# Optimization experiments

Hardware: AMD Instinct MI355X
Metric: run time of the kernel (lower is better)

Reference implementation:

```python
"""Hybrid bidirectional encoder trunk: DEPTH layers, each = adaLN-modulated pre-RMSNorm parallel-mixer sub-layer
(differential attention with rotary || bidirectional S5 diagonal state space + GLU, merged by per-channel sigmoid gates,
one output projection) followed by an adaLN-modulated pre-RMSNorm ConvFFN sub-layer; final RMSNorm.

Inputs:  x (BATCH, SEQ, D_MODEL) float32, c (BATCH, D_MODEL) float32 conditioning vector, plus per-layer parameters
         stacked along a leading DEPTH axis.
Output:  (BATCH, SEQ, D_MODEL)
"""
import math
import jax, jax.numpy as jnp
from jax import lax

D_MODEL = 1024
BATCH = 8
SEQ = 4096
DEPTH = 2

N_HEADS = 8
HEAD_DIM = 64
ROPE_THETA = 10000.0
Q_BLOCK = 128
SSM_WIDTH = 512
SSM_GROUP = 16
SSM_GROUPS = SSM_WIDTH // SSM_GROUP
SSM_STATE = 64
DT_MIN = 1e-3
DT_MAX = 1e-1
D_FF = 2816
CONV_WIDTH = 3
EPS = 1e-6
SUBLN_EPS = 1e-5

QK_WIDTH = 2 * N_HEADS * HEAD_DIM
V_WIDTH = N_HEADS * 2 * HEAD_DIM
SPLIT_IDX = [QK_WIDTH, 2 * QK_WIDTH, 2 * QK_WIDTH + V_WIDTH,
             2 * QK_WIDTH + V_WIDTH + SSM_WIDTH, 2 * QK_WIDTH + V_WIDTH + SSM_WIDTH + D_MODEL]
IN_WIDTH = 2 * QK_WIDTH + V_WIDTH + SSM_WIDTH + 2 * D_MODEL


def rmsnorm(x, w, eps=EPS):
    xf = x.astype(jnp.float32)
    y = xf * lax.rsqrt(jnp.mean(xf * xf, axis=-1, keepdims=True) + eps)
    return (y * w.astype(jnp.float32)).astype(x.dtype)


def rope_tables(seq):
    half = HEAD_DIM // 2
    inv_freq = ROPE_THETA ** (-jnp.arange(0, half, dtype=jnp.float32) / half)
    ang = jnp.arange(seq, dtype=jnp.float32)[:, None] * inv_freq[None, :]
    return jnp.cos(ang)[:, None, :], jnp.sin(ang)[:, None, :]


def apply_rope(x, cos, sin):
    half = HEAD_DIM // 2
    x1, x2 = x[..., :half], x[..., half:]
    out = jnp.concatenate([x1 * cos - x2 * sin, x2 * cos + x1 * sin], axis=-1)
    return out.astype(x.dtype)


def diff_attention(q, k, v, lam, sub_w, lambda_init):
    B, S = q.shape[0], q.shape[1]
    nb = S // Q_BLOCK
    scale = 1.0 / math.sqrt(HEAD_DIM)
    qb = q.reshape(B, nb, Q_BLOCK, 2 * N_HEADS, HEAD_DIM).transpose(1, 0, 2, 3, 4)

    def attend_block(qblk):
        s = jnp.einsum('bqhd,bkhd->bhqk', qblk, k).astype(jnp.float32) * scale
        p = jax.nn.softmax(s, axis=-1).reshape(B, N_HEADS, 2, Q_BLOCK, S)
        a = p[:, :, 0] - lam * p[:, :, 1]
        return jnp.einsum('bhqk,bkhe->bqhe', a.astype(v.dtype), v)

    o = lax.map(attend_block, qb)
    o = o.transpose(1, 0, 2, 3, 4).reshape(B, S, N_HEADS, 2 * HEAD_DIM)
    o = rmsnorm(o, sub_w, SUBLN_EPS) * (1.0 - lambda_init)
    return o.reshape(B, S, V_WIDTH)


def s5_direction(u, lam_re, lam_im, log_dt, b_re, b_im, c_re, c_im, reverse):
    S = u.shape[0]
    lam_re = lam_re.astype(jnp.float32)
    lam_im = lam_im.astype(jnp.float32)
    dt = jnp.exp(log_dt.astype(jnp.float32))[:, None]
    mag = jnp.exp(lam_re * dt)
    ang = lam_im * dt
    abar_re = mag * jnp.cos(ang)
    abar_im = mag * jnp.sin(ang)
    den = lam_re * lam_re + lam_im * lam_im
    nr = abar_re - 1.0
    ni = abar_im
    f_re = (nr * lam_re + ni * lam_im) / den
    f_im = (ni * lam_re - nr * lam_im) / den
    b_re = b_re.astype(jnp.float32)
    b_im = b_im.astype(jnp.float32)
    bb_re = f_re[..., None] * b_re - f_im[..., None] * b_im
    bb_im = f_re[..., None] * b_im + f_im[..., None] * b_re
    bu_re = jnp.einsum('sbgn,gpn->sbgp', u, bb_re)
    bu_im = jnp.einsum('sbgn,gpn->sbgp', u, bb_im)
    G, P = abar_re.shape
    a_re = jnp.broadcast_to(abar_re[None, None], (S, 1, G, P))
    a_im = jnp.broadcast_to(abar_im[None, None], (S, 1, G, P))

    def combine(e1, e2):
        a1r, a1i, b1r, b1i = e1
        a2r, a2i, b2r, b2i = e2
        return (a2r * a1r - a2i * a1i,
                a2r * a1i + a2i * a1r,
                a2r * b1r - a2i * b1i + b2r,
                a2r * b1i + a2i * b1r + b2i)

    _, _, xr, xi = lax.associative_scan(combine, (a_re, a_im, bu_re, bu_im), axis=0, reverse=reverse)
    return (jnp.einsum('sbgp,gnp->sbgn', xr, c_re.astype(jnp.float32))
            - jnp.einsum('sbgp,gnp->sbgn', xi, c_im.astype(jnp.float32)))


def bidirectional_s5(u, lam_re, lam_im, log_dt, b_re, b_im, c_re, c_im, d_skip):
    B, S, _ = u.shape
    us = u.astype(jnp.float32).transpose(1, 0, 2).reshape(S, B, SSM_GROUPS, SSM_GROUP)
    y_fwd = s5_direction(us, lam_re[0], lam_im[0], log_dt[0], b_re[0], b_im[0], c_re[0], c_im[0], False)
    y_bwd = s5_direction(us, lam_re[1], lam_im[1], log_dt[1], b_re[1], b_im[1], c_re[1], c_im[1], True)
    y = y_fwd + y_bwd + d_skip.astype(jnp.float32).reshape(SSM_GROUPS, SSM_GROUP) * us
    return y.reshape(S, B, SSM_WIDTH).transpose(1, 0, 2).astype(u.dtype)


def depthwise_conv_centred(x, w, b):
    xp = jnp.pad(x, ((0, 0), (1, 1), (0, 0)))
    return xp[:, :-2] * w[0] + xp[:, 1:-1] * w[1] + xp[:, 2:] * w[2] + b


def setup_inputs(seed: int = 0) -> dict:
    key = jax.random.key(seed)
    ks = jax.random.split(key, 32)
    f32 = jnp.float32
    L, G, P, N = DEPTH, SSM_GROUPS, SSM_STATE, SSM_GROUP

    def nrm(k, shape, scale):
        return jax.random.normal(k, shape, f32) * scale

    n_idx = jnp.arange(P, dtype=f32)
    lam_re = -0.5 + 0.01 * jax.random.normal(ks[14], (L, 2, G, P), f32)
    lam_im = math.pi * n_idx + 0.01 * jax.random.normal(ks[15], (L, 2, G, P), f32)
    log_dt = jax.random.uniform(ks[16], (L, 2, G), f32, math.log(DT_MIN), math.log(DT_MAX))
    inv_sqrt2 = 1.0 / math.sqrt(2.0)

    return {
        "x": nrm(ks[0], (BATCH, SEQ, D_MODEL), 1.0),
        "c": nrm(ks[1], (BATCH, D_MODEL), 1.0),
        "norm1_w": 1.0 + nrm(ks[2], (L, D_MODEL), 0.01),
        "norm2_w": 1.0 + nrm(ks[3], (L, D_MODEL), 0.01),
        "ada_w": nrm(ks[4], (L, D_MODEL, 6 * D_MODEL), D_MODEL ** -0.5),
        "ada_b": nrm(ks[5], (L, 6 * D_MODEL), 0.01),
        "w_in": nrm(ks[6], (L, D_MODEL, IN_WIDTH), D_MODEL ** -0.5),
        "lam_q1": nrm(ks[7], (L, HEAD_DIM), 0.1),
        "lam_k1": nrm(ks[8], (L, HEAD_DIM), 0.1),
        "lam_q2": nrm(ks[9], (L, HEAD_DIM), 0.1),
        "lam_k2": nrm(ks[10], (L, HEAD_DIM), 0.1),
        "subln_w": 1.0 + nrm(ks[11], (L, 2 * HEAD_DIM), 0.01),
        "w_attn_out": nrm(ks[12], (L, V_WIDTH, D_MODEL), V_WIDTH ** -0.5),
        "ssm_lam_re": lam_re,
        "ssm_lam_im": lam_im,
        "ssm_log_dt": log_dt,
        "ssm_b_re": nrm(ks[17], (L, 2, G, P, N), N ** -0.5 * inv_sqrt2),
        "ssm_b_im": nrm(ks[18], (L, 2, G, P, N), N ** -0.5 * inv_sqrt2),
        "ssm_c_re": nrm(ks[19], (L, 2, G, N, P), P ** -0.5 * inv_sqrt2),
        "ssm_c_im": nrm(ks[20], (L, 2, G, N, P), P ** -0.5 * inv_sqrt2),
        "ssm_d": nrm(ks[21], (L, SSM_WIDTH), 1.0),
        "w_glu_a": nrm(ks[22], (L, SSM_WIDTH, D_MODEL), SSM_WIDTH ** -0.5),
        "w_glu_b": nrm(ks[23], (L, SSM_WIDTH, D_MODEL), SSM_WIDTH ** -0.5),
        "w_out": nrm(ks[24], (L, D_MODEL, D_MODEL), D_MODEL ** -0.5),
        "w_up": nrm(ks[25], (L, D_MODEL, 2 * D_FF), D_MODEL ** -0.5),
        "conv_w": nrm(ks[26], (L, CONV_WIDTH, 2 * D_FF), CONV_WIDTH ** -0.5),
        "conv_b": nrm(ks[27], (L, 2 * D_FF), 0.01),
        "w_down": nrm(ks[28], (L, D_FF, D_MODEL), D_FF ** -0.5),
        "final_w": 1.0 + nrm(ks[29], (D_MODEL,), 0.01),
    }


def reference(x, c, norm1_w, norm2_w, ada_w, ada_b, w_in, lam_q1, lam_k1, lam_q2, lam_k2, subln_w,
              w_attn_out, ssm_lam_re, ssm_lam_im, ssm_log_dt, ssm_b_re, ssm_b_im, ssm_c_re, ssm_c_im,
              ssm_d, w_glu_a, w_glu_b, w_out, w_up, conv_w, conv_b, w_down, final_w):
    B, S, _ = x.shape
    cos, sin = rope_tables(S)
    c_act = jax.nn.silu(c)
    for l in range(DEPTH):
        lambda_init = 0.8 - 0.6 * math.exp(-0.3 * l)
        mod = c_act @ ada_w[l] + ada_b[l]
        shift1, scale1, gate1, shift2, scale2, gate2 = [m[:, None, :] for m in jnp.split(mod, 6, axis=-1)]

        h = rmsnorm(x, norm1_w[l]) * (1.0 + scale1) + shift1
        proj = h @ w_in[l]
        q, k, v, u, g_attn, g_ssm = jnp.split(proj, SPLIT_IDX, axis=-1)

        q = apply_rope(q.reshape(B, S, 2 * N_HEADS, HEAD_DIM), cos, sin)
        k = apply_rope(k.reshape(B, S, 2 * N_HEADS, HEAD_DIM), cos, sin)
        v = v.reshape(B, S, N_HEADS, 2 * HEAD_DIM)
        lam = (jnp.exp(jnp.sum(lam_q1[l] * lam_k1[l]).astype(jnp.float32))
               - jnp.exp(jnp.sum(lam_q2[l] * lam_k2[l]).astype(jnp.float32)) + lambda_init)
        o_attn = diff_attention(q, k, v, lam, subln_w[l], lambda_init) @ w_attn_out[l]

        y = bidirectional_s5(u, ssm_lam_re[l], ssm_lam_im[l], ssm_log_dt[l], ssm_b_re[l], ssm_b_im[l],
                             ssm_c_re[l], ssm_c_im[l], ssm_d[l])
        y = jax.nn.gelu(y)
        o_ssm = (y @ w_glu_a[l]) * jax.nn.sigmoid(y @ w_glu_b[l])

        merged = jax.nn.sigmoid(g_attn) * o_attn + jax.nn.sigmoid(g_ssm) * o_ssm
        x = x + gate1 * (merged @ w_out[l])

        h = rmsnorm(x, norm2_w[l]) * (1.0 + scale2) + shift2
        up = depthwise_conv_centred(h @ w_up[l], conv_w[l], conv_b[l])
        val, gt = jnp.split(up, 2, axis=-1)
        x = x + gate2 * ((jax.nn.silu(gt) * val) @ w_down[l])
    return rmsnorm(x, final_w)
```

## Files before the change

kernel.hip:

```cpp
#include <hip/hip_runtime.h>
#include <hip/hip_cooperative_groups.h>
#include <cstdio>
#include <cstdint>
namespace cg = cooperative_groups;

#define LAS __attribute__((address_space(3)))
typedef unsigned short bf16_t;
typedef short bf16x8 __attribute__((ext_vector_type(8)));
typedef short s16x4 __attribute__((ext_vector_type(4)));
typedef float f32x2 __attribute__((ext_vector_type(2)));
typedef float f32x4 __attribute__((ext_vector_type(4)));
typedef float f32x16 __attribute__((ext_vector_type(16)));
typedef unsigned u32x2 __attribute__((ext_vector_type(2)));
typedef unsigned u32x4 __attribute__((ext_vector_type(4)));

constexpr int NB = 8, SEQ = 4096, DM = 1024, T = NB * SEQ, DFF = 2816, NUP = 2 * DFF, NWAVES = 8, NTHR = 512;
constexpr int CH = 32, NCH = SEQ / CH, KX = 768;
constexpr size_t MiB = 1u << 20;
constexpr size_t WS_MOD = 1 * MiB, WS_ROPE = 2 * MiB, WS_PW = 3 * MiB, WS_BB = 5 * MiB, WS_KM = 6 * MiB;
constexpr size_t WS_WQKVU = 8 * MiB, WS_WG = 15 * MiB, WS_WAO = 19 * MiB, WS_WGLU = 21 * MiB, WS_WOUT = 23 * MiB, WS_WUP = 25 * MiB, WS_WDOWN = 36 * MiB;
constexpr size_t WS_TMAT = 42 * MiB, WS_EMAT = 66 * MiB, WS_XN = 74 * MiB;
constexpr size_t WS_Q = 138 * MiB, WS_K = 202 * MiB, WS_V = 266 * MiB, WS_UEXT = 330 * MiB, WS_XLOC = 378 * MiB, WS_SCR = 410 * MiB;
constexpr size_t WS_UP = 138 * MiB, WS_ACT = 314 * MiB, WS_END = 490 * MiB;
constexpr int LDS_BYTES = 147456;

struct Params {
    const float* in[29];
    float* out;
    unsigned char* ws;
};
enum { I_X = 0, I_C, I_N1W, I_N2W, I_ADAW, I_ADAB, I_WIN, I_LQ1, I_LK1, I_LQ2, I_LK2, I_SUBW, I_WAO, I_SLRE, I_SLIM, I_SLDT, I_SBRE, I_SBIM, I_SCRE, I_SCIM, I_SD,
       I_WGA, I_WGB, I_WOUT, I_WUP, I_CONVW, I_CONVB, I_WDOWN, I_FINW };

__device__ __forceinline__ unsigned cvt_pk_bf16(float lo, float hi) { unsigned r; asm volatile("v_cvt_pk_bf16_f32 %0, %1, %2" : "=v"(r) : "v"(lo), "v"(hi)); return r; }
__device__ __forceinline__ float bf_lo(unsigned w) { return __uint_as_float(w << 16); }
__device__ __forceinline__ float bf_hi(unsigned w) { return __uint_as_float(w & 0xffff0000u); }
__device__ __forceinline__ float sigmoidf_(float x) { return 1.0f / (1.0f + __expf(-x)); }
__device__ __forceinline__ float gelu_tanh(float x) { const float z = 0.7978845608028654f * (x + 0.044715f * x * x * x); return x / (1.0f + __expf(-2.0f * z)); }
__device__ __forceinline__ float wave_sum(float v) {
#pragma unroll
    for (int o = 1; o < 64; o <<= 1) v += __shfl_xor(v, o);
    return v;
}

namespace pg8 {
constexpr int BM = 256, BK = 64, HALF = 128, HTB = HALF * BK * 2, NXCD = 8, WGM = 8;
__host__ __device__ __forceinline__ int lds_byte(int r, int c) { const int st = (r >> 4) * 2 + (c >> 5), rr = r & 15, cc = c & 31, ob = rr * 64 + cc * 2; return st * 1024 + (ob ^ (((ob >> 9) & 1) << 5)); }
__host__ __device__ __forceinline__ void stage_rc(int b, int& R, int& C) { const int st = b / 1024, sb = b % 1024, swz = sb ^ (((sb >> 9) & 1) << 5); R = (st >> 1) * 16 + swz / 64; C = (st & 1) * 32 + (swz % 64) / 2; }

struct Unit { int pm, pn, grp; };
struct Gemm { const bf16_t* A; const bf16_t* Bt; int lda, ldb, K, nM, nN, ngrp; };
struct Order {
    int nM, nN, ngrp, nwg, G, c;
    __device__ void init(const Gemm& g, int G_, int c_) { nM = g.nM; nN = g.nN; ngrp = g.ngrp; nwg = nM * nN * ngrp; G = G_; c = c_; }
    __device__ bool next(int i, Unit& u) const {
        const long L = (long)i * G + c; if (L >= nwg) return false;
        if (ngrp == 1) {
            int wgid = (int)L; { const int q = nwg / NXCD, r = nwg % NXCD, xcd = wgid % NXCD, off = wgid / NXCD; wgid = (xcd < r ? xcd * (q + 1) : r * (q + 1) + (xcd - r) * q) + off; }
            const int nig = WGM * nN, gid = wgid / nig, fm = gid * WGM, gsz = (nM - fm) < WGM ? (nM - fm) : WGM;
            u.pm = fm + ((wgid % nig) % gsz); u.pn = (wgid % nig) / gsz; u.grp = 0;
        } else {
            const int per = nM * nN; const int w = (int)(L % per); u.grp = (int)(L / per); u.pm = w % nM; u.pn = w / nM;
        }
        return true;
    }
};

struct Epi {
    int mode, layer;
    bf16_t *Q, *Kb, *Vb, *Uext, *Y, *UPh;
    float* xloc; const float* rope; const float* gate; const float* base; float* xout;
    __device__ __forceinline__ void operator()(const f32x4 (&acc)[2][2][4][2], const Unit& u, int wr, int wc, int fr, int fq) const {
        const int colt = u.pn * BM;
#pragma unroll
        for (int ai = 0; ai < 2; ++ai)
#pragma unroll
            for (int m = 0; m < 4; ++m) {
                const int rl = ai * HALF + wr * 64 + m * 16 + fr;
                const int row = u.pm * BM + rl;
#pragma unroll
                for (int bj = 0; bj < 2; ++bj)
#pragma unroll
                    for (int n = 0; n < 2; ++n) {
                        const int cl = bj * HALF + wc * 32 + n * 16 + fq * 4;
                        const f32x4 v = acc[ai][bj][m][n];
                        if (mode == 1) {
                            if (colt < 2048) {
                                bf16_t* dst = colt < 1024 ? Q : Kb; const int cc = (colt & 1023) + cl; const int s = row & (SEQ - 1); const int i = (cc & 63) >> 1;
                                const f32x4 cs = *(const f32x4*)(rope + ((size_t)s * 32 + i) * 2);
                                const float o0 = v[0] * cs[0] - v[1] * cs[1], o1 = v[1] * cs[0] + v[0] * cs[1], o2 = v[2] * cs[2] - v[3] * cs[3], o3 = v[3] * cs[2] + v[2] * cs[3];
                                u32x2 w; w.x = cvt_pk_bf16(o0, o1); w.y = cvt_pk_bf16(o2, o3); *(u32x2*)(dst + (size_t)row * DM + cc) = w;
                            } else if (colt < 3072) {
                                u32x2 w; w.x = cvt_pk_bf16(v[0], v[1]); w.y = cvt_pk_bf16(v[2], v[3]); *(u32x2*)(Vb + (size_t)row * DM + (colt - 2048) + cl) = w;
                            } else {
                                const int uc = colt - 3072 + cl, g = uc >> 4, ni = uc & 15; const int b = row >> 12, s = row & (SEQ - 1), ch = s >> 5, sl = s & 31;
                                u32x2 w; w.x = cvt_pk_bf16(v[0], v[1]); w.y = cvt_pk_bf16(v[2], v[3]);
                                *(u32x2*)(Uext + ((size_t)(g * (NB * NCH) + b * NCH + ch)) * KX + sl * 16 + ni) = w;
                            }
                        } else if (mode == 2) {
                            *(f32x4*)(xloc + ((size_t)(u.grp * (NB * NCH) + row)) * 256 + cl) = v;
                        } else if (mode == 3) {
                            const int b = row >> 7, ch = row & 127; const int nn = colt + cl, t = nn >> 4, no = nn & 15; const size_t tok = (size_t)b * SEQ + ch * CH + t;
                            u32x2 w; w.x = cvt_pk_bf16(gelu_tanh(v[0]), gelu_tanh(v[1])); w.y = cvt_pk_bf16(gelu_tanh(v[2]), gelu_tanh(v[3]));
                            *(u32x2*)(Y + tok * 512 + u.grp * 16 + no) = w;
                        } else if (mode == 4) {
                            bf16_t* dst = colt < 1024 ? Kb : Vb; const int cc = (colt & 1023) + cl;
                            u32x2 w; w.x = cvt_pk_bf16(sigmoidf_(v[0]), sigmoidf_(v[1])); w.y = cvt_pk_bf16(sigmoidf_(v[2]), sigmoidf_(v[3])); *(u32x2*)(dst + (size_t)row * DM + cc) = w;
                        } else if (mode == 5) {
                            if (n == 0) {
                                const f32x4 bv = acc[ai][bj][m][1]; const int cc = u.pn * 128 + bj * 64 + wc * 16 + fq * 4; bf16_t* p = Vb + (size_t)row * DM + cc;
                                const u32x2 sg = *(const u32x2*)p;
                                u32x2 w; w.x = cvt_pk_bf16(v[0] * sigmoidf_(bv[0]) * bf_lo(sg.x), v[1] * sigmoidf_(bv[1]) * bf_hi(sg.x));
                                w.y = cvt_pk_bf16(v[2] * sigmoidf_(bv[2]) * bf_lo(sg.y), v[3] * sigmoidf_(bv[3]) * bf_hi(sg.y)); *(u32x2*)p = w;
                            }
                        } else if (mode == 6) {
                            const int cc = colt + cl; bf16_t* p = Kb + (size_t)row * DM + cc; const u32x2 sg = *(const u32x2*)p; const u32x2 os = *(const u32x2*)(Vb + (size_t)row * DM + cc);
                            u32x2 w; w.x = cvt_pk_bf16(bf_lo(sg.x) * v[0] + bf_lo(os.x), bf_hi(sg.x) * v[1] + bf_hi(os.x)); w.y = cvt_pk_bf16(bf_lo(sg.y) * v[2] + bf_lo(os.y), bf_hi(sg.y) * v[3] + bf_hi(os.y));
                            *(u32x2*)p = w;
                        } else if (mode == 7) {
                            const int cc = colt + cl; const int b = row >> 12; const f32x4 gt = *(const f32x4*)(gate + (size_t)b * 6144 + cc); const size_t off = (size_t)row * DM + cc;
                            const f32x4 bs = *(const f32x4*)(base + off); *(f32x4*)(xout + off) = bs + gt * v;
                        } else {
                            u32x2 w; w.x = cvt_pk_bf16(v[0], v[1]); w.y = cvt_pk_bf16(v[2], v[3]); *(u32x2*)(UPh + (size_t)row * NUP + colt + cl) = w;
                        }
                    }
            }
    }
};

__device__ __forceinline__ void gemm_phase(LAS unsigned char* lds, const Gemm g, const Order& S, const Epi& E) {
    int tid = threadIdx.x; asm volatile("" : "+v"(tid));
    const int wid = __builtin_amdgcn_readfirstlane(tid >> 6), lane = tid & 63, wr = wid >> 2, wc = wid & 3, fr = lane & 15, fq = lane >> 4;
    const int K = g.K, nt = K / BK;
    unsigned voffA[2], voffB[2];
#pragma unroll
    for (int i = 0; i < 2; ++i) { int R, C; stage_rc(tid * 16 + i * 8192, R, C); voffA[i] = (unsigned)(R * g.lda + C) * 2u; voffB[i] = (unsigned)(R * g.ldb + C) * 2u; }
    const size_t kstep = (size_t)(BK * 2);
    const size_t hstepA = (size_t)HALF * g.lda * 2, hstepB = (size_t)HALF * g.ldb * 2;
    const size_t tstepA = 2 * hstepA, tstepB = 2 * hstepB;
    const unsigned ldsw = (unsigned)wid * 1024u;
    const int aoff = lds_byte(wr * 64 + fr, fq * 8), boff = lds_byte(wc * 32 + fr, fq * 8);
#define PG8_SA(b, h) (((b) * 2 + (h)) * HTB)
#define PG8_SB(b, h) ((4 + (b) * 2 + (h)) * HTB)
#define PG8_STAGE(bufoff, gbase, voff) do { _Pragma("unroll") for (int _i = 0; _i < 2; ++_i) \
        __builtin_amdgcn_global_load_lds((const unsigned*)((const char*)(gbase) + (voff)[_i]), (LAS unsigned*)(lds + (bufoff) + ldsw + _i * 8192), 16, 0, 0); } while (0)
#define PG8_LDA(dst, b, h) do { _Pragma("unroll") for (int m = 0; m < 4; ++m) _Pragma("unroll") for (int k = 0; k < 2; ++k) dst[m][k] = *(const LAS bf16x8*)(lds + PG8_SA(b, h) + aoff + m * 2048 + k * 1024); } while (0)
#define PG8_LDB(dst, b, h) do { _Pragma("unroll") for (int n = 0; n < 2; ++n) _Pragma("unroll") for (int k = 0; k < 2; ++k) dst[n][k] = *(const LAS bf16x8*)(lds + PG8_SB(b, h) + boff + n * 2048 + k * 1024); } while (0)
#define PG8_MMA(ai, bj, At, Bt) do { __builtin_amdgcn_s_setprio(1); _Pragma("unroll") for (int m = 0; m < 4; ++m) _Pragma("unroll") for (int n = 0; n < 2; ++n) _Pragma("unroll") for (int k = 0; k < 2; ++k) \
        acc[ai][bj][m][n] = __builtin_amdgcn_mfma_f32_16x16x32_bf16(Bt[n][k], At[m][k], acc[ai][bj][m][n], 0, 0, 0); __builtin_amdgcn_s_setprio(0); } while (0)
#define PG8_WAIT_V(n) asm volatile("s_waitcnt vmcnt(" #n ")" ::: "memory")
#define PG8_WAIT_L(n) asm volatile("s_waitcnt lgkmcnt(" #n ")" ::: "memory")
#define PG8_BAR __builtin_amdgcn_s_barrier()
#define PG8_SCHED __builtin_amdgcn_sched_barrier(0)
    Unit cur, nxt; int ui = 0;
    if (!S.next(0, cur)) return;
    f32x4 acc[2][2][4][2];
#pragma unroll
    for (int a = 0; a < 2; ++a)
#pragma unroll
        for (int b = 0; b < 2; ++b)
#pragma unroll
            for (int m = 0; m < 4; ++m)
#pragma unroll
                for (int n = 0; n < 2; ++n) acc[a][b][m][n] = (f32x4){0.f, 0.f, 0.f, 0.f};
    bf16x8 At[4][2], B0[2][2], B1[2][2];
    const char* cA = (const char*)g.A + (size_t)(cur.grp * g.nM + cur.pm) * tstepA; const char* cB = (const char*)g.Bt + (size_t)(cur.grp * g.nN + cur.pn) * tstepB;
    PG8_STAGE(PG8_SB(0, 0), cB, voffB); PG8_STAGE(PG8_SB(0, 1), cB + hstepB, voffB); PG8_STAGE(PG8_SA(0, 0), cA, voffA); PG8_STAGE(PG8_SA(0, 1), cA + hstepA, voffA);
    if (wr == 1) PG8_BAR;
    PG8_WAIT_V(2); PG8_BAR;
    PG8_STAGE(PG8_SB(1, 0), cB + kstep, voffB); PG8_STAGE(PG8_SA(1, 0), cA + kstep, voffA); PG8_STAGE(PG8_SB(1, 1), cB + hstepB + kstep, voffB);
    PG8_WAIT_V(6); PG8_BAR;
    for (;;) {
        const bool has_next = S.next(ui + 1, nxt);
        const char* nA = has_next ? (const char*)g.A + (size_t)(nxt.grp * g.nM + nxt.pm) * tstepA : cA; const char* nB = has_next ? (const char*)g.Bt + (size_t)(nxt.grp * g.nN + nxt.pn) * tstepB : cB;
        for (int t = 0; t < nt; t += 2) {
            const bool last = (t == nt - 2);
            const char* a1 = cA + (size_t)(t + 1) * kstep;
            const char* a2 = last ? nA : cA + (size_t)(t + 2) * kstep; const char* b2 = last ? nB : cB + (size_t)(t + 2) * kstep;
            const char* a3 = a2 + kstep; const char* b3 = b2 + kstep;
            PG8_LDB(B0, 0, 0); PG8_LDB(B1, 0, 1); PG8_SCHED; PG8_LDA(At, 0, 0); PG8_STAGE(PG8_SA(1, 1), a1 + hstepA, voffA);
            PG8_WAIT_V(8); PG8_WAIT_L(0); PG8_BAR; PG8_MMA(0, 0, At, B0); PG8_MMA(0, 1, At, B1); PG8_BAR; PG8_SCHED;
            PG8_LDA(At, 0, 1); PG8_STAGE(PG8_SB(0, 0), b2, voffB); PG8_STAGE(PG8_SB(0, 1), b2 + hstepB, voffB); PG8_STAGE(PG8_SA(0, 0), a2, voffA);
            PG8_WAIT_V(8); PG8_WAIT_L(0); PG8_BAR; PG8_MMA(1, 0, At, B0); PG8_MMA(1, 1, At, B1); PG8_BAR; PG8_SCHED;
            PG8_LDB(B0, 1, 0); PG8_LDB(B1, 1, 1); PG8_SCHED; PG8_LDA(At, 1, 0); PG8_STAGE(PG8_SA(0, 1), a2 + hstepA, voffA);
            PG8_WAIT_V(8); PG8_WAIT_L(0); PG8_BAR; PG8_MMA(0, 0, At, B0); PG8_MMA(0, 1, At, B1); PG8_BAR; PG8_SCHED;
            PG8_LDA(At, 1, 1); PG8_STAGE(PG8_SB(1, 0), b3, voffB); PG8_STAGE(PG8_SB(1, 1), b3 + hstepB, voffB); PG8_STAGE(PG8_SA(1, 0), a3, voffA);
            PG8_WAIT_V(8); PG8_WAIT_L(0); PG8_BAR; PG8_MMA(1, 0, At, B0); PG8_MMA(1, 1, At, B1); PG8_BAR; PG8_SCHED;
        }
        if (wr == 0) PG8_BAR;
        E(acc, cur, wr, wc, fr, fq);
        if (!has_next) break;
#pragma unroll
        for (int a = 0; a < 2; ++a)
#pragma unroll
            for (int b = 0; b < 2; ++b)
#pragma unroll
                for (int m = 0; m < 4; ++m)
#pragma unroll
                    for (int n = 0; n < 2; ++n) acc[a][b][m][n] = (f32x4){0.f, 0.f, 0.f, 0.f};
        cur = nxt; cA = nA; cB = nB; ++ui;
        if (wr == 1) PG8_BAR;
    }
    PG8_WAIT_V(0);
    PG8_BAR;
#undef PG8_SA
#undef PG8_SB
#undef PG8_STAGE
#undef PG8_LDA
#undef PG8_LDB
#undef PG8_MMA
#undef PG8_WAIT_V
#undef PG8_WAIT_L
#undef PG8_BAR
#undef PG8_SCHED
}
}

namespace att {
constexpr int D = 128, NW = 8, QBLK = 32, KVBLK = 64, LD = DM;
constexpr float SCALE = 0.125f, THR = 8.f;
constexpr size_t SHM_V = KVBLK * D * 2, SHM_K = KVBLK * 64 * 2;
#define KSWZ(row, colB) ((row) * 128 + ((colB) ^ ((((row) >> 1) & 7) << 4)))
#define SBAR() __builtin_amdgcn_sched_barrier(0)
__device__ __forceinline__ int crow(int r, int hi) { return (r & 3) + 8 * (r >> 2) + 4 * hi; }
__device__ __forceinline__ void partialSM(f32x16& p0, f32x16& p1, float& m_reg, float& mn, float& alpha) {
    constexpr float C = SCALE * 1.4426950408889634f;
    float pmax = p0[0];
#pragma unroll
    for (int r = 1; r < 16; ++r) pmax = fmaxf(pmax, p0[r]);
#pragma unroll
    for (int r = 0; r < 16; ++r) pmax = fmaxf(pmax, p1[r]);
    { auto rr = __builtin_amdgcn_permlane32_swap(__float_as_uint(pmax), __float_as_uint(pmax), false, false);
      pmax = fmaxf(__uint_as_float(rr[0]), __uint_as_float(rr[1])); }
    if (__builtin_expect(__all(pmax - m_reg <= THR / SCALE), 1)) { mn = m_reg; alpha = 1.f; }
    else { mn = fmaxf(m_reg, pmax); alpha = __builtin_amdgcn_exp2f((m_reg - mn) * C); m_reg = mn; }
    const float mnC = -mn * C;
#pragma unroll
    for (int r = 0; r < 16; ++r) p0[r] = fmaf(p0[r], C, mnC);
#pragma unroll
    for (int r = 0; r < 16; ++r) p1[r] = fmaf(p1[r], C, mnC);
#pragma unroll
    for (int r = 0; r < 16; ++r) p0[r] = __builtin_amdgcn_exp2f(p0[r]);
}
__device__ __forceinline__ void finishSM(f32x16& p0, f32x16& p1, float alpha, float& l_reg, bf16x8& pa0, bf16x8& pa1, bf16x8& pa2, bf16x8& pa3) {
#pragma unroll
    for (int r = 0; r < 16; ++r) p1[r] = __builtin_amdgcn_exp2f(p1[r]);
    float ps = 0;
#pragma unroll
    for (int r = 0; r < 16; ++r) ps += p0[r];
#pragma unroll
    for (int r = 0; r < 16; ++r) ps += p1[r];
    { auto rr = __builtin_amdgcn_permlane32_swap(__float_as_uint(ps), __float_as_uint(ps), false, false);
      ps = __uint_as_float(rr[0]) + __uint_as_float(rr[1]); }
    l_reg = l_reg * alpha + ps;
#define PK4(P, BASE, OUT) do { unsigned a0 = cvt_pk_bf16(P[BASE + 0], P[BASE + 1]), a1 = cvt_pk_bf16(P[BASE + 2], P[BASE + 3]);   \
    unsigned b0 = cvt_pk_bf16(P[BASE + 4], P[BASE + 5]), b1 = cvt_pk_bf16(P[BASE + 6], P[BASE + 7]);                              \
    auto r0 = __builtin_amdgcn_permlane32_swap(a0, b0, false, false); auto r1 = __builtin_amdgcn_permlane32_swap(a1, b1, false, false); \
    u32x4 w = {r0[0], r1[0], r0[1], r1[1]}; OUT = *reinterpret_cast<bf16x8*>(&w); } while (0)
    PK4(p0, 0, pa0); PK4(p0, 8, pa1); PK4(p1, 0, pa2); PK4(p1, 8, pa3);
#undef PK4
}
__device__ __forceinline__ void qkt(f32x16& p0, f32x16& p1, const char* Ks, const bf16x8* qr, int r32, int hi) {
    p0 = f32x16{}; p1 = f32x16{};
#pragma unroll
    for (int d0 = 0; d0 < 4; ++d0) { const int cb = (d0 * 16 + hi * 8) * 2;
        const bf16x8 b0 = *reinterpret_cast<const bf16x8*>(Ks + KSWZ(r32, cb));
        const bf16x8 b1 = *reinterpret_cast<const bf16x8*>(Ks + KSWZ(32 + r32, cb));
        p0 = __builtin_amdgcn_mfma_f32_32x32x16_bf16(b0, qr[d0], p0, 0, 0, 0);
        p1 = __builtin_amdgcn_mfma_f32_32x32x16_bf16(b1, qr[d0], p1, 0, 0, 0); }
}
__device__ __forceinline__ int v_st(int k, int c) { const int kk = (k & ~0xC) | ((k & 4) << 1) | ((k & 8) >> 1); return ((kk >> 3) * 4 + (c >> 5)) * 512 + ((kk & 7) * 32 + (c & 31)) * 2; }
__device__ __forceinline__ int v_rd_base(int lane) { return ((lane & 3) << 3) | (((lane >> 2) & 3) << 6) | (((lane >> 4) & 1) << 5) | (((lane >> 5) & 1) << 8); }
constexpr int v_rd_off(int d0, int ks, int half) { return d0 * 512 + ks * 4096 + half * 2048; }
template <int OFF> __device__ __forceinline__ s16x4 tr_read(int vb) {
    s16x4 r; asm volatile("ds_read_b64_tr_b16 %0, %1 offset:%2" : "=&v"(r) : "v"(vb), "i"(OFF) : "memory"); return r;
}
template <int D0> __device__ __forceinline__ void pv_one(f32x16& od, int vb, bf16x8 pa0, bf16x8 pa1, bf16x8 pa2, bf16x8 pa3) {
    const s16x4 l0 = tr_read<v_rd_off(D0, 0, 0)>(vb), h0 = tr_read<v_rd_off(D0, 0, 1)>(vb), l1 = tr_read<v_rd_off(D0, 1, 0)>(vb), h1 = tr_read<v_rd_off(D0, 1, 1)>(vb);
    const s16x4 l2 = tr_read<v_rd_off(D0, 2, 0)>(vb), h2 = tr_read<v_rd_off(D0, 2, 1)>(vb), l3 = tr_read<v_rd_off(D0, 3, 0)>(vb), h3 = tr_read<v_rd_off(D0, 3, 1)>(vb);
    asm volatile("s_waitcnt lgkmcnt(0)" ::: "memory"); SBAR();
#define PK(L, H) (bf16x8){L[0], L[1], L[2], L[3], H[0], H[1], H[2], H[3]}
    od = __builtin_amdgcn_mfma_f32_32x32x16_bf16(pa0, PK(l0, h0), od, 0, 0, 0);
    od = __builtin_amdgcn_mfma_f32_32x32x16_bf16(pa1, PK(l1, h1), od, 0, 0, 0);
    od = __builtin_amdgcn_mfma_f32_32x32x16_bf16(pa2, PK(l2, h2), od, 0, 0, 0);
    od = __builtin_amdgcn_mfma_f32_32x32x16_bf16(pa3, PK(l3, h3), od, 0, 0, 0);
#undef PK
}
__device__ __forceinline__ void pv_d0(f32x16* o, int vb, bf16x8 pa0, bf16x8 pa1, bf16x8 pa2, bf16x8 pa3) {
    pv_one<0>(o[0], vb, pa0, pa1, pa2, pa3); pv_one<1>(o[1], vb, pa0, pa1, pa2, pa3); pv_one<2>(o[2], vb, pa0, pa1, pa2, pa3); pv_one<3>(o[3], vb, pa0, pa1, pa2, pa3);
}

__device__ __forceinline__ void attn_pass(const bf16_t* __restrict__ Qb, const bf16_t* __restrict__ Kh, const bf16_t* __restrict__ Vh, f32x16 (&o)[4], float (&rli)[16], char* lds) {
    int tid = threadIdx.x; asm volatile("" : "+v"(tid));
    const int wid = tid >> 6, lane = tid & 63, r32 = lane & 31, hi = lane >> 5;
    char* V_lds = lds; char* K_lds = lds + 2 * SHM_V;
    float* ws = (float*)(lds + 2 * SHM_V + 2 * SHM_K) + wid * 64; float* li_l = ws; float* al_l = ws + 32;
    float m_reg = -1e30f, l_reg = 0; bf16x8 qr[4];
#pragma unroll
    for (int d = 0; d < 4; ++d) o[d] = f32x16{};
    const bf16_t* Qw = Qb + (long)(wid * QBLK + r32) * LD + hi * 8;
#pragma unroll
    for (int d0 = 0; d0 < 4; ++d0) qr[d0] = *reinterpret_cast<const bf16x8*>(Qw + d0 * 16);
    const int sr = tid >> 4, sc = (tid & 15) * 8, vst0 = v_st(sr, sc), vst1 = v_st(32 + sr, sc);
    const int kr = tid >> 3, kc = (tid & 7) * 8, kst = KSWZ(kr, kc * 2);
    const int vb0 = (int)(uintptr_t)V_lds + v_rd_base(lane);
    struct { bf16x8 vs0, vs1, ks0; } sr_[2];
#define SLOAD(i, k0) do { sr_[i].vs0 = *reinterpret_cast<const bf16x8*>(&Vh[(long)((k0) + sr) * LD + sc]); sr_[i].vs1 = *reinterpret_cast<const bf16x8*>(&Vh[(long)((k0) + 32 + sr) * LD + sc]); \
    sr_[i].ks0 = *reinterpret_cast<const bf16x8*>(&Kh[(long)((k0) + kr) * LD + kc]); } while (0)
#define SWRITE(b, i) do { *(bf16x8*)(V_lds + (b) * SHM_V + vst0) = sr_[i].vs0; *(bf16x8*)(V_lds + (b) * SHM_V + vst1) = sr_[i].vs1; *(bf16x8*)(K_lds + (b) * SHM_K + kst) = sr_[i].ks0; } while (0)
#define SWAIT() asm volatile("s_waitcnt vmcnt(3)" ::: "memory")
#define RESC(a) do { if (__any((a) < 1.f)) { if (hi == 0) al_l[r32] = (a); asm volatile("s_waitcnt lgkmcnt(0)" ::: "memory"); \
    _Pragma("unroll") for (int d = 0; d < 4; ++d) _Pragma("unroll") for (int r = 0; r < 16; ++r) o[d][r] *= al_l[crow(r, hi)]; } } while (0)
    f32x16 pA0, pA1, pB0, pB1; float mnA, mnB, alA, alB; bf16x8 pa0, pa1, pa2, pa3; const int NT = SEQ / KVBLK;
    constexpr int SE = 0, SO = 1;
    SLOAD(SE, 0); asm volatile("s_waitcnt vmcnt(0)" ::: "memory"); SWRITE(0, SE); __syncthreads();
    qkt(pA0, pA1, K_lds, qr, r32, hi); partialSM(pA0, pA1, m_reg, mnA, alA);
    SLOAD(SO, KVBLK); SLOAD(SE, 2 * KVBLK);
    SWAIT(); SWRITE(1, SO); __syncthreads();
    for (int j = 1; j + 1 < NT; j += 2) {
        SBAR(); qkt(pB0, pB1, K_lds + SHM_K, qr, r32, hi);
        finishSM(pA0, pA1, alA, l_reg, pa0, pa1, pa2, pa3); SBAR();
        SLOAD(SO, (j + 2) * KVBLK); SBAR();
        pv_d0(o, vb0, pa0, pa1, pa2, pa3); partialSM(pB0, pB1, m_reg, mnB, alB);
        __syncthreads(); SWAIT(); SWRITE(0, SE);
        RESC(alB); __syncthreads();
        SBAR(); qkt(pA0, pA1, K_lds, qr, r32, hi);
        finishSM(pB0, pB1, alB, l_reg, pa0, pa1, pa2, pa3); SBAR();
        if (j + 3 < NT) SLOAD(SE, (j + 3) * KVBLK); SBAR();
        pv_d0(o, vb0 + (int)SHM_V, pa0, pa1, pa2, pa3); partialSM(pA0, pA1, m_reg, mnA, alA);
        __syncthreads(); SWAIT(); SWRITE(1, SO);
        RESC(alA); __syncthreads();
    }
    SBAR(); qkt(pB0, pB1, K_lds + SHM_K, qr, r32, hi);
    finishSM(pA0, pA1, alA, l_reg, pa0, pa1, pa2, pa3); SBAR();
    pv_d0(o, vb0, pa0, pa1, pa2, pa3); partialSM(pB0, pB1, m_reg, mnB, alB);
    __syncthreads(); RESC(alB);
    finishSM(pB0, pB1, alB, l_reg, pa0, pa1, pa2, pa3); SBAR();
    pv_d0(o, vb0 + (int)SHM_V, pa0, pa1, pa2, pa3);
    if (hi == 0) li_l[r32] = l_reg; asm volatile("s_waitcnt lgkmcnt(0)" ::: "memory");
#pragma unroll
    for (int r = 0; r < 16; ++r) rli[r] = __builtin_amdgcn_rcpf(li_l[crow(r, hi)]);
    __syncthreads();
#undef SLOAD
#undef SWRITE
#undef SWAIT
#undef RESC
}

__device__ __forceinline__ void attn_unit(int b, int h, int qb, const bf16_t* Q, const bf16_t* K, const bf16_t* V, bf16_t* O, float* scr, float lam, float onem, const float* subw, char* lds) {
    int tid = threadIdx.x; asm volatile("" : "+v"(tid));
    const int wid = tid >> 6, lane = tid & 63, r32 = lane & 31, hi = lane >> 5;
    const size_t rowbase = (size_t)b * SEQ;
    f32x16 o[4]; float rli[16];
#pragma unroll 1
    for (int pass = 0; pass < 2; ++pass) {
        const int sub = 2 * h + pass;
        attn_pass(Q + (rowbase + (size_t)qb * 256) * LD + sub * 64, K + rowbase * LD + sub * 64, V + rowbase * LD + h * 128, o, rli, lds);
        int t2 = tid; asm volatile("" : "+v"(t2));
        const int lane2 = t2 & 63, r32b = lane2 & 31, hib = lane2 >> 5, wid2 = t2 >> 6;
        float* sp = scr + (size_t)t2 * 64;
        if (pass == 0) {
#pragma unroll
            for (int d0 = 0; d0 < 4; ++d0)
#pragma unroll
                for (int r4 = 0; r4 < 4; ++r4) *(f32x4*)(sp + d0 * 16 + r4 * 4) = (f32x4){o[d0][4 * r4] * rli[4 * r4], o[d0][4 * r4 + 1] * rli[4 * r4 + 1], o[d0][4 * r4 + 2] * rli[4 * r4 + 2], o[d0][4 * r4 + 3] * rli[4 * r4 + 3]};
        } else {
            float ss[16];
#pragma unroll
            for (int r = 0; r < 16; ++r) ss[r] = 0.f;
#pragma unroll
            for (int d0 = 0; d0 < 4; ++d0)
#pragma unroll
                for (int r4 = 0; r4 < 4; ++r4) { const f32x4 o1 = *(const f32x4*)(sp + d0 * 16 + r4 * 4);
#pragma unroll
                    for (int q = 0; q < 4; ++q) { const int r = 4 * r4 + q; const float v = o1[q] - lam * (o[d0][r] * rli[r]); o[d0][r] = v; ss[r] += v * v; } }
#pragma unroll
            for (int r = 0; r < 16; ++r) {
#pragma unroll
                for (int x = 1; x < 32; x <<= 1) ss[r] += __shfl_xor(ss[r], x);
                ss[r] = rsqrtf(ss[r] * (1.0f / 128.0f) + 1e-5f) * onem; }
            bf16_t* Ow = O + (rowbase + (size_t)qb * 256 + wid2 * QBLK + 4 * hib) * LD + h * 128 + r32b;
#pragma unroll
            for (int d0 = 0; d0 < 4; ++d0) { const float sw = subw[d0 * 32 + r32b];
#pragma unroll
                for (int r = 0; r < 16; ++r) { const unsigned w = cvt_pk_bf16(o[d0][r] * ss[r] * sw, 0.f); Ow[(size_t)((r & 3) + 8 * (r >> 2)) * LD + d0 * 32] = (bf16_t)(w & 0xffffu); } }
        }
    }
}
#undef SBAR
}

__device__ __forceinline__ void transpose_item(const float* W, const float* W2, int K, int ldw, int coff, int sel, int ndst, bf16_t* WT, LAS float* scr, int item, int lane) {
    const int nblk = ndst / 32, kb = item / nblk, nb = item % nblk, k0 = 64 * kb, n0 = 32 * nb;
    const int nd = n0 + (lane & 31); int sc = nd + coff; const float* Wp = W;
    if (sel == 1 && nd < 2048) { const int j = nd & 63; sc = (nd & ~63) + (j & 1) * 32 + (j >> 1); }
    if (sel == 2) { sc = (nd >> 5) * 16 + (nd & 15); if ((nd >> 4) & 1) Wp = W2; }
#pragma unroll 8
    for (int i = 0; i < 32; ++i) { const int kk = 2 * i + (lane >> 5); scr[kk * 33 + (lane & 31)] = Wp[(size_t)(k0 + kk) * ldw + sc]; }
    asm volatile("s_waitcnt lgkmcnt(0)" ::: "memory");
    const int c = lane & 7;
#pragma unroll
    for (int j = 0; j < 4; ++j) { const int n = (lane >> 3) + 8 * j; const LAS float* s = scr + (8 * c) * 33 + n;
        u32x4 o; o.x = cvt_pk_bf16(s[0 * 33], s[1 * 33]); o.y = cvt_pk_bf16(s[2 * 33], s[3 * 33]); o.z = cvt_pk_bf16(s[4 * 33], s[5 * 33]); o.w = cvt_pk_bf16(s[6 * 33], s[7 * 33]);
        *(u32x4*)(WT + (size_t)(n0 + n) * K + k0 + 8 * c) = o; }
    asm volatile("s_waitcnt lgkmcnt(0)" ::: "memory");
}

#define XB_TMO      128
#define XB_XCNT(j)  (256  + 64 * (j))
#define XB_XSUB(j)  (1280 + 64 * (j))
#define XB_XGEN(j)  (2304 + 64 * (j))
#define XB_TOP      3328
#define XB_TOPGEN   3392
#define XCD_BAR_WORDS 3456
#define XB_SPIN_CAP (1u << 22)
__device__ __forceinline__ unsigned xb_ld(unsigned* p)              { return __hip_atomic_load(p, __ATOMIC_RELAXED, __HIP_MEMORY_SCOPE_AGENT); }
__device__ __forceinline__ unsigned xb_add(unsigned* p, unsigned v) { return __hip_atomic_fetch_add(p, v, __ATOMIC_RELAXED, __HIP_MEMORY_SCOPE_AGENT); }
__device__ __forceinline__ unsigned xb_xcc_id() { return (unsigned)__builtin_amdgcn_s_getreg((3 << 11) | 20) & 0xFu; }
#define XB_SPIN(cond, bar) do { unsigned _sp = 0; while (cond) { __builtin_amdgcn_s_sleep(1); \
    if ((++_sp & 255u) == 0u) { if (xb_ld(&(bar)[XB_TMO])) break; if (_sp > XB_SPIN_CAP) { atomicAdd(&(bar)[XB_TMO], 1u); break; } } } } while (0)
struct XcdBarrier { unsigned* bar; unsigned x; volatile LAS unsigned* st; };
__device__ __forceinline__ void xcd_barrier_complete(unsigned* bar, unsigned x, unsigned& nloc, unsigned& nx) {
    const unsigned G = gridDim.x * gridDim.y * gridDim.z;
    unsigned sum, cnt, mine, sp = 0u;
    for (;;) {
        sum = 0u; cnt = 0u; mine = 0u;
#pragma unroll
        for (unsigned j = 0; j < 16; ++j) { const unsigned c = xb_ld(&bar[XB_XCNT(j)]); sum += c; cnt += (c > 0u) ? 1u : 0u; mine = (j == x) ? c : mine; }
        if (sum == G) break;
        __builtin_amdgcn_s_sleep(1);
        if ((++sp & 255u) == 0u) { if (xb_ld(&bar[XB_TMO])) break; if (sp > XB_SPIN_CAP) { atomicAdd(&bar[XB_TMO], 1u); break; } }
    }
    nloc = mine > 0u ? mine : 1u; nx = cnt > 0u ? cnt : 1u;
}
__device__ __forceinline__ void xcd_barrier(const XcdBarrier& b) {
    asm volatile("s_waitcnt vmcnt(0)" ::: "memory");
    __syncthreads();
    if (threadIdx.x == 0) {
        unsigned* bar = b.bar;
        __builtin_amdgcn_s_waitcnt(0);
        unsigned nloc = b.st[0], nx = b.st[1];
        if (nloc == 0u) { xcd_barrier_complete(bar, b.x, nloc, nx); b.st[0] = nloc; b.st[1] = nx; }
        const unsigned old = xb_add(&bar[XB_XSUB(b.x)], 1u);
        const unsigned gen = old / nloc;
        if (old + 1u == (gen + 1u) * nloc) {
            __builtin_amdgcn_fence(__ATOMIC_RELEASE, "agent");
            asm volatile("s_waitcnt vmcnt(0)" ::: "memory");
            const unsigned og = xb_add(&bar[XB_TOP], 1u);
            const unsigned tg = og / nx;
            if (og + 1u == (tg + 1u) * nx) xb_add(&bar[XB_TOPGEN], 1u);
            else XB_SPIN(xb_ld(&bar[XB_TOPGEN]) == tg, bar);
            __builtin_amdgcn_fence(__ATOMIC_ACQUIRE, "agent");
            xb_add(&bar[XB_XGEN(b.x)], 1u);
            asm volatile("s_waitcnt vmcnt(0)" ::: "memory");
        } else {
            XB_SPIN(xb_ld(&bar[XB_XGEN(b.x)]) == gen, bar);
            __builtin_amdgcn_fence(__ATOMIC_ACQUIRE, "agent");
            asm volatile("s_waitcnt vmcnt(0)" ::: "memory");
        }
    }
    __syncthreads();
}

__global__ void __launch_bounds__(NTHR, 2) mega(Params P) {
    extern __shared__ __attribute__((aligned(16))) unsigned char lds_raw[];
    cg::grid_group grid = cg::this_grid();
    LAS unsigned char* lds = (LAS unsigned char*)lds_raw;
    const int G = gridDim.x, bx = blockIdx.x; const int vcu = (G % 8 == 0) ? (bx % 8) * (G / 8) + bx / 8 : bx;
    const int NGW = G * NWAVES; const long NGT = (long)G * NTHR;
    float* xo = P.out;
    { unsigned* bw = (unsigned*)P.ws; if (bx == 0) for (int i = threadIdx.x; i < XCD_BAR_WORDS; i += NTHR) __hip_atomic_store(bw + i, 0u, __ATOMIC_RELAXED, __HIP_MEMORY_SCOPE_AGENT);
      if (threadIdx.x < 2) ((volatile LAS unsigned*)(lds + LDS_BYTES - 64))[threadIdx.x] = 0u; }
    __threadfence();
    grid.sync();
    XcdBarrier xbar; xbar.bar = (unsigned*)P.ws; xbar.x = xb_xcc_id(); xbar.st = (volatile LAS unsigned*)(lds + LDS_BYTES - 64);
    if (threadIdx.x == 0) (void)xb_add(&xbar.bar[XB_XCNT(xbar.x)], 1u);
#define GRID_BAR() xcd_barrier(xbar)
#define PH_INIT unsigned char* ws = P.ws; int tid = threadIdx.x; int L = l; asm volatile("" : "+s"(ws), "+v"(tid), "+s"(L)); \
    const int lane = tid & 63, wave = __builtin_amdgcn_readfirstlane(tid >> 6); const int gw = vcu * NWAVES + wave; const long gtid = (long)vcu * NTHR + tid; (void)lane; (void)gw; (void)gtid; \
    float* MOD = (float*)(ws + WS_MOD); float* ROPE = (float*)(ws + WS_ROPE); f32x2* PW = (f32x2*)(ws + WS_PW); f32x2* BB = (f32x2*)(ws + WS_BB); float* KM = (float*)(ws + WS_KM); \
    bf16_t* WQKVU = (bf16_t*)(ws + WS_WQKVU); bf16_t* WG = (bf16_t*)(ws + WS_WG); bf16_t* WAO = (bf16_t*)(ws + WS_WAO); bf16_t* WGLU = (bf16_t*)(ws + WS_WGLU); \
    bf16_t* WOUT = (bf16_t*)(ws + WS_WOUT); bf16_t* WUP = (bf16_t*)(ws + WS_WUP); bf16_t* WDOWN = (bf16_t*)(ws + WS_WDOWN); \
    bf16_t* TMAT = (bf16_t*)(ws + WS_TMAT); bf16_t* EMAT = (bf16_t*)(ws + WS_EMAT); bf16_t* XN = (bf16_t*)(ws + WS_XN); \
    bf16_t* QB = (bf16_t*)(ws + WS_Q); bf16_t* KB = (bf16_t*)(ws + WS_K); bf16_t* VB = (bf16_t*)(ws + WS_V); bf16_t* UEXT = (bf16_t*)(ws + WS_UEXT); \
    float* XLOC = (float*)(ws + WS_XLOC); bf16_t* YB = (bf16_t*)(ws + WS_XLOC); float* SCR = (float*)(ws + WS_SCR); \
    bf16_t* UPH = (bf16_t*)(ws + WS_UP); bf16_t* ACT = (bf16_t*)(ws + WS_ACT); \
    (void)MOD; (void)ROPE; (void)PW; (void)BB; (void)KM; (void)WQKVU; (void)WG; (void)WAO; (void)WGLU; (void)WOUT; (void)WUP; (void)WDOWN; (void)TMAT; (void)EMAT; (void)XN; (void)QB; (void)KB; (void)VB; (void)UEXT; (void)XLOC; (void)YB; (void)SCR; (void)UPH; (void)ACT
#define MAKE_E pg8::Epi E{}; E.layer = L; E.Q = QB; E.Kb = KB; E.Vb = VB; E.Uext = UEXT; E.Y = YB; E.UPh = UPH; E.xloc = XLOC; E.rope = ROPE; E.xout = xo

#define RUN_GEMM(A_, Bt_, lda_, ldb_, K_, nM_, nN_, ngrp_, epi_) do { pg8::Gemm g_{A_, Bt_, lda_, ldb_, K_, nM_, nN_, ngrp_}; pg8::Order S_; S_.init(g_, G, bx); pg8::gemm_phase(lds, g_, S_, epi_); } while (0)

#pragma unroll 1
    for (int l = 0; l < 2; ++l) {
        const float lambda_init = (l == 0) ? 0.2f : 0.35550906759f;
        {
            PH_INIT;
            LAS float* scr = (LAS float*)(lds + wave * 16384);
            const int I1 = 16 * 112, I2 = 16 * 64, I3 = 16 * 32, I4 = 8 * 64, I5 = 16 * 32, I6 = 16 * 176, I7 = 44 * 32, NI = I1 + I2 + I3 + I4 + I5 + I6 + I7;
            const float* win = P.in[I_WIN] + (size_t)L * DM * 5632;
            for (int it = gw; it < NI; it += NGW) {
                int r = it;
                if (r < I1) { transpose_item(win, nullptr, 1024, 5632, 0, 1, 3584, WQKVU, scr, r, lane); continue; } r -= I1;
                if (r < I2) { transpose_item(win, nullptr, 1024, 5632, 3584, 0, 2048, WG, scr, r, lane); continue; } r -= I2;
                if (r < I3) { transpose_item(P.in[I_WAO] + (size_t)L * DM * DM, nullptr, 1024, 1024, 0, 0, 1024, WAO, scr, r, lane); continue; } r -= I3;
                if (r < I4) { transpose_item(P.in[I_WGA] + (size_t)L * 512 * DM, P.in[I_WGB] + (size_t)L * 512 * DM, 512, 1024, 0, 2, 2048, WGLU, scr, r, lane); continue; } r -= I4;
                if (r < I5) { transpose_item(P.in[I_WOUT] + (size_t)L * DM * DM, nullptr, 1024, 1024, 0, 0, 1024, WOUT, scr, r, lane); continue; } r -= I5;
                if (r < I6) { transpose_item(P.in[I_WUP] + (size_t)L * DM * NUP, nullptr, 1024, NUP, 0, 0, NUP, WUP, scr, r, lane); continue; } r -= I6;
                transpose_item(P.in[I_WDOWN] + (size_t)L * DFF * DM, nullptr, DFF, 1024, 0, 0, 1024, WDOWN, scr, r, lane);
            }
            for (long i = gtid; i < 2 * 32 * 33 * 64; i += NGT) {
                const int p = (int)(i & 63); const int tau = (int)((i >> 6) % 33); const int dg = (int)(i / (64 * 33));
                const size_t li = ((size_t)L * 64 + dg) * 64 + p; const float lr = P.in[I_SLRE][li], lim = P.in[I_SLIM][li]; const float dt = expf(P.in[I_SLDT][L * 64 + dg]);
                const float mag = expf(lr * dt * (float)tau), ang = (lim * dt) * (float)tau;
                PW[i] = (f32x2){mag * cosf(ang), mag * sinf(ang)};
            }
            for (long i = gtid; i < 2 * 32 * 64 * 16; i += NGT) {
                const int p = (int)((i >> 4) & 63); const int dg = (int)(i >> 10);
                const size_t li = ((size_t)L * 64 + dg) * 64 + p; const float lr = P.in[I_SLRE][li], lim = P.in[I_SLIM][li]; const float dt = expf(P.in[I_SLDT][L * 64 + dg]);
                const float mag = expf(lr * dt), ang = lim * dt; const float ar = mag * cosf(ang), ai = mag * sinf(ang);
                const float den = lr * lr + lim * lim, nr = ar - 1.0f, ni_ = ai;
                const float fre = (nr * lr + ni_ * lim) / den, fim = (ni_ * lr - nr * lim) / den;
                const size_t bi = (size_t)L * 2 * 32 * 64 * 16 + i; const float br = P.in[I_SBRE][bi], bim = P.in[I_SBIM][bi];
                BB[i] = (f32x2){fre * br - fim * bim, fre * bim + fim * br};
            }
            if (L == 0) {
                for (long i = gtid; i < SEQ * 32; i += NGT) { const int s = (int)(i >> 5), f = (int)(i & 31);
                    const float inv = powf(10000.0f, -(float)f / 32.0f); const float ang = (float)s * inv; ROPE[2 * i] = cosf(ang); ROPE[2 * i + 1] = sinf(ang); }
                LAS float* cact = (LAS float*)lds; LAS float* red = (LAS float*)(lds + 32768);
                __syncthreads();
                for (int it = bx; it < 192; it += G) {
                    const int ll = it / 96, j0 = (it % 96) * 64;
                    for (int i = tid; i < NB * DM; i += NTHR) { const float cv = P.in[I_C][i]; cact[i] = cv / (1.0f + expf(-cv)); }
                    __syncthreads();
                    float a[NB];
#pragma unroll
                    for (int b = 0; b < NB; ++b) a[b] = 0.f;
                    const float* aw = P.in[I_ADAW] + (size_t)ll * DM * 6144 + j0 + lane;
                    for (int k = wave * 128; k < wave * 128 + 128; ++k) { const float wv = aw[(size_t)k * 6144];
#pragma unroll
                        for (int b = 0; b < NB; ++b) a[b] += cact[b * DM + k] * wv; }
#pragma unroll
                    for (int b = 0; b < NB; ++b) red[(wave * NB + b) * 64 + lane] = a[b];
                    __syncthreads();
                    { const int b = tid >> 6; float s = P.in[I_ADAB][ll * 6144 + j0 + lane];
#pragma unroll
                      for (int w = 0; w < NWAVES; ++w) s += red[(w * NB + b) * 64 + lane];
                      MOD[((size_t)ll * NB + b) * 6144 + j0 + lane] = s; }
                    __syncthreads();
                }
            }
        }
        GRID_BAR();
        {
            PH_INIT;
            const float* xin = (L == 0) ? P.in[I_X] : xo; const float* nw = P.in[I_N1W] + L * DM;
            for (int m = gw; m < T; m += NGW) {
                const int b = m >> 12; const f32x4* xr = (const f32x4*)(xin + (size_t)m * DM) + lane; f32x4 v[4]; float s = 0.f;
#pragma unroll
                for (int j = 0; j < 4; ++j) { v[j] = xr[64 * j]; s += (v[j][0] * v[j][0] + v[j][1] * v[j][1]) + (v[j][2] * v[j][2] + v[j][3] * v[j][3]); }
                const float r = rsqrtf(wave_sum(s) * (1.0f / DM) + 1e-6f);
                const float* md = MOD + ((size_t)L * NB + b) * 6144;
#pragma unroll
                for (int j = 0; j < 4; ++j) { const int col = lane * 4 + 256 * j; const f32x4 w4 = *(const f32x4*)(nw + col), sh = *(const f32x4*)(md + col), sc = *(const f32x4*)(md + 1024 + col);
                    const f32x4 hv = v[j] * r * w4 * (sc + 1.0f) + sh; u32x2 w; w.x = cvt_pk_bf16(hv[0], hv[1]); w.y = cvt_pk_bf16(hv[2], hv[3]); *(u32x2*)(XN + (size_t)m * DM + col) = w; }
            }
            for (long i = gtid; i < 2 * 32 * 32 * 256; i += NGT) {
                const int ni = (int)(i & 15), no = (int)((i >> 4) & 15), tau = (int)((i >> 8) & 31), dg = (int)(i >> 13);
                const float* cre = P.in[I_SCRE] + (((size_t)L * 64 + dg) * 16 + no) * 64; const float* cim = P.in[I_SCIM] + (((size_t)L * 64 + dg) * 16 + no) * 64;
                const f32x2* pw = PW + ((size_t)dg * 33 + tau) * 64; const f32x2* bb = BB + (size_t)dg * 1024 + ni; float acc = 0.f;
                for (int p = 0; p < 64; ++p) { const f32x2 w = pw[p], bv = bb[p * 16]; const float cr = cre[p], ci = cim[p]; const float zr = cr * w.x - ci * w.y, zi = cr * w.y + ci * w.x; acc += zr * bv.x - zi * bv.y; }
                KM[i] = acc;
            }
            for (long i = gtid; i < 32 * 256 * 64; i += NGT) {
                const int k8 = (int)(i & 63), n = (int)((i >> 6) & 255), g = (int)(i >> 14); const int dir = n >> 7, ri = (n >> 6) & 1, p = n & 63; const int s = k8 >> 1, ni0 = (k8 & 1) * 8;
                const int e = dir == 0 ? (CH - 1 - s) : s; const f32x2 w = PW[((size_t)(dir * 32 + g) * 33 + e) * 64 + p]; const f32x2* bb = BB + ((size_t)(dir * 32 + g) * 64 + p) * 16 + ni0;
                float o[8];
#pragma unroll
                for (int q = 0; q < 8; ++q) { const f32x2 bv = bb[q]; o[q] = ri == 0 ? (w.x * bv.x - w.y * bv.y) : (w.x * bv.y + w.y * bv.x); }
                u32x4 ov; ov.x = cvt_pk_bf16(o[0], o[1]); ov.y = cvt_pk_bf16(o[2], o[3]); ov.z = cvt_pk_bf16(o[4], o[5]); ov.w = cvt_pk_bf16(o[6], o[7]);
                *(u32x4*)(EMAT + ((size_t)g * 256 + n) * 512 + k8 * 8) = ov;
            }
            for (long i = gtid; i < 32 * 512 * 32; i += NGT) {
                const int c8 = (int)(i & 31), n = (int)((i >> 5) & 511), g = (int)(i >> 14); const int t = n >> 4, no = n & 15; const int dir = c8 >> 4, ri = (c8 >> 3) & 1, p0 = (c8 & 7) * 8;
                const int e = dir == 0 ? (t + 1) : (CH - t); const f32x2* pw = PW + ((size_t)(dir * 32 + g) * 33 + e) * 64 + p0;
                const float* cre = P.in[I_SCRE] + ((((size_t)L * 2 + dir) * 32 + g) * 16 + no) * 64 + p0; const float* cim = P.in[I_SCIM] + ((((size_t)L * 2 + dir) * 32 + g) * 16 + no) * 64 + p0;
                float o[8];
#pragma unroll
                for (int q = 0; q < 8; ++q) { const f32x2 w = pw[q]; const float cr = cre[q], ci = cim[q]; o[q] = ri == 0 ? (cr * w.x - ci * w.y) : -(cr * w.y + ci * w.x); }
                u32x4 ov; ov.x = cvt_pk_bf16(o[0], o[1]); ov.y = cvt_pk_bf16(o[2], o[3]); ov.z = cvt_pk_bf16(o[4], o[5]); ov.w = cvt_pk_bf16(o[6], o[7]);
                *(u32x4*)(TMAT + ((size_t)g * 512 + n) * KX + 512 + c8 * 8) = ov;
            }
        }
        GRID_BAR();
        { PH_INIT; MAKE_E; E.mode = 1; RUN_GEMM(XN, WQKVU, 1024, 1024, 1024, 128, 14, 1, E); }
        GRID_BAR();
        { PH_INIT; MAKE_E; E.mode = 2; RUN_GEMM(UEXT, EMAT, KX, 512, 512, 4, 1, 32, E); }
        {
            PH_INIT;
            const float* dsk = P.in[I_SD] + L * 512;
            for (long i = gtid; i < 32 * 512 * 64; i += NGT) {
                const int k8 = (int)(i & 63), n = (int)((i >> 6) & 511), g = (int)(i >> 15); const int t = n >> 4, no = n & 15, s = k8 >> 1, ni0 = (k8 & 1) * 8;
                float o[8];
                if (t != s) { const int dir = t > s ? 0 : 1, tau = t > s ? t - s : s - t; const float* km = KM + ((((size_t)(dir * 32 + g)) * 32 + tau) * 16 + no) * 16 + ni0;
#pragma unroll
                    for (int q = 0; q < 8; ++q) o[q] = km[q];
                } else { const float* k0 = KM + (((size_t)(g) * 32) * 16 + no) * 16 + ni0; const float* k1 = KM + (((size_t)(32 + g) * 32) * 16 + no) * 16 + ni0;
#pragma unroll
                    for (int q = 0; q < 8; ++q) o[q] = k0[q] + k1[q] + ((ni0 + q) == no ? dsk[g * 16 + no] : 0.f);
                }
                u32x4 ov; ov.x = cvt_pk_bf16(o[0], o[1]); ov.y = cvt_pk_bf16(o[2], o[3]); ov.z = cvt_pk_bf16(o[4], o[5]); ov.w = cvt_pk_bf16(o[6], o[7]);
                *(u32x4*)(TMAT + ((size_t)g * 512 + n) * KX + k8 * 8) = ov;
            }
        }
        GRID_BAR();
        {
            PH_INIT;
            const long i = gtid;
            if (i < 32 * NB * 2 * 64) {
                const int p = (int)(i & 63), dir = (int)((i >> 6) & 1), b = (int)((i >> 7) & 7), g = (int)(i >> 10);
                const f32x2 al = PW[((size_t)(dir * 32 + g) * 33 + CH) * 64 + p];
                float xr = 0.f, xi = 0.f;
                const float* xl = XLOC + ((size_t)g * (NB * NCH) + b * NCH) * 256 + dir * 128 + p;
                bf16_t* ue = UEXT + ((size_t)g * (NB * NCH) + b * NCH) * KX + 512 + dir * 128 + p;
#pragma unroll 4
                for (int cc = 0; cc < NCH; ++cc) {
                    const int c = dir == 0 ? cc : NCH - 1 - cc;
                    const float lr = xl[(size_t)c * 256], li = xl[(size_t)c * 256 + 64];
                    ue[(size_t)c * KX] = (bf16_t)(cvt_pk_bf16(xr, 0.f) & 0xffffu); ue[(size_t)c * KX + 64] = (bf16_t)(cvt_pk_bf16(xi, 0.f) & 0xffffu);
                    const float nr = al.x * xr - al.y * xi + lr, nim = al.x * xi + al.y * xr + li; xr = nr; xi = nim;
                }
            }
        }
        GRID_BAR();
        {
            PH_INIT;
            float s1 = wave_sum(P.in[I_LQ1][L * 64 + lane] * P.in[I_LK1][L * 64 + lane]), s2 = wave_sum(P.in[I_LQ2][L * 64 + lane] * P.in[I_LK2][L * 64 + lane]);
            const float lam = expf(s1) - expf(s2) + lambda_init;
            for (int i = 0; i < 4; ++i) { const int u = i * G + vcu; if (u >= 1024) break; const int bh = u >> 4, qb = u & 15;
                att::attn_unit(bh >> 3, bh & 7, qb, QB, KB, VB, QB, SCR + (size_t)bx * 32768, lam, 1.0f - lambda_init, P.in[I_SUBW] + L * 128, (char*)lds_raw); }
            __syncthreads();
        }
        { PH_INIT; MAKE_E; E.mode = 3; RUN_GEMM(UEXT, TMAT, KX, KX, KX, 4, 2, 32, E); }
        GRID_BAR();
        { PH_INIT; MAKE_E; E.mode = 4; RUN_GEMM(XN, WG, 1024, 1024, 1024, 128, 8, 1, E); }
        GRID_BAR();
        { PH_INIT; MAKE_E; E.mode = 5; RUN_GEMM(YB, WGLU, 512, 512, 512, 128, 8, 1, E); }
        GRID_BAR();
        { PH_INIT; MAKE_E; E.mode = 6; RUN_GEMM(QB, WAO, 1024, 1024, 1024, 128, 4, 1, E); }
        GRID_BAR();
        { PH_INIT; MAKE_E; E.mode = 7; E.gate = MOD + (size_t)L * NB * 6144 + 2048; E.base = (L == 0) ? P.in[I_X] : xo; RUN_GEMM(KB, WOUT, 1024, 1024, 1024, 128, 4, 1, E); }
        GRID_BAR();
        {
            PH_INIT;
            const float* nw = P.in[I_N2W] + L * DM;
            for (int m = gw; m < T; m += NGW) {
                const int b = m >> 12; const f32x4* xr = (const f32x4*)(xo + (size_t)m * DM) + lane; f32x4 v[4]; float s = 0.f;
#pragma unroll
                for (int j = 0; j < 4; ++j) { v[j] = xr[64 * j]; s += (v[j][0] * v[j][0] + v[j][1] * v[j][1]) + (v[j][2] * v[j][2] + v[j][3] * v[j][3]); }
                const float r = rsqrtf(wave_sum(s) * (1.0f / DM) + 1e-6f);
                const float* md = MOD + ((size_t)L * NB + b) * 6144 + 3072;
#pragma unroll
                for (int j = 0; j < 4; ++j) { const int col = lane * 4 + 256 * j; const f32x4 w4 = *(const f32x4*)(nw + col), sh = *(const f32x4*)(md + col), sc = *(const f32x4*)(md + 1024 + col);
                    const f32x4 hv = v[j] * r * w4 * (sc + 1.0f) + sh; u32x2 w; w.x = cvt_pk_bf16(hv[0], hv[1]); w.y = cvt_pk_bf16(hv[2], hv[3]); *(u32x2*)(XN + (size_t)m * DM + col) = w; }
            }
        }
        GRID_BAR();
#pragma unroll 1
        for (int hf = 0; hf < 2; ++hf) {
            { PH_INIT; MAKE_E; E.mode = 8; RUN_GEMM(XN + (size_t)hf * 16384 * DM, WUP, 1024, 1024, 1024, 64, 22, 1, E); }
            GRID_BAR();
            {
                PH_INIT;
                const float* cw = P.in[I_CONVW] + (size_t)L * 3 * NUP; const float* cb = P.in[I_CONVB] + (size_t)L * NUP;
                for (long it = gtid; it < 1024L * 352; it += NGT) {
                    const int rb = (int)(it / 352), jc = (int)(it % 352), j = jc * 8, r0 = rb * 16;
                    float wv[3][8], wg[3][8], bv[8], bg[8];
#pragma unroll
                    for (int k = 0; k < 3; ++k)
#pragma unroll
                        for (int q = 0; q < 8; ++q) { wv[k][q] = cw[k * NUP + j + q]; wg[k][q] = cw[k * NUP + DFF + j + q]; }
#pragma unroll
                    for (int q = 0; q < 8; ++q) { bv[q] = cb[j + q]; bg[q] = cb[DFF + j + q]; }
                    u32x4 pv_, pg_, cv_, cg_, nv_, ng_;
                    const u32x4 z4 = (u32x4){0u, 0u, 0u, 0u};
                    if ((r0 & (SEQ - 1)) != 0) { pv_ = *(const u32x4*)(UPH + (size_t)(r0 - 1) * NUP + j); pg_ = *(const u32x4*)(UPH + (size_t)(r0 - 1) * NUP + DFF + j); } else { pv_ = z4; pg_ = z4; }
                    cv_ = *(const u32x4*)(UPH + (size_t)r0 * NUP + j); cg_ = *(const u32x4*)(UPH + (size_t)r0 * NUP + DFF + j);
#pragma unroll 1
                    for (int r = r0; r < r0 + 16; ++r) {
                        if (((r + 1) & (SEQ - 1)) != 0) { nv_ = *(const u32x4*)(UPH + (size_t)(r + 1) * NUP + j); ng_ = *(const u32x4*)(UPH + (size_t)(r + 1) * NUP + DFF + j); } else { nv_ = z4; ng_ = z4; }
                        float o[8];
#pragma unroll
                        for (int q2 = 0; q2 < 4; ++q2) {
                            const float v0 = wv[0][2 * q2] * bf_lo(pv_[q2]) + wv[1][2 * q2] * bf_lo(cv_[q2]) + wv[2][2 * q2] * bf_lo(nv_[q2]) + bv[2 * q2];
                            const float v1 = wv[0][2 * q2 + 1] * bf_hi(pv_[q2]) + wv[1][2 * q2 + 1] * bf_hi(cv_[q2]) + wv[2][2 * q2 + 1] * bf_hi(nv_[q2]) + bv[2 * q2 + 1];
                            const float g0 = wg[0][2 * q2] * bf_lo(pg_[q2]) + wg[1][2 * q2] * bf_lo(cg_[q2]) + wg[2][2 * q2] * bf_lo(ng_[q2]) + bg[2 * q2];
                            const float g1 = wg[0][2 * q2 + 1] * bf_hi(pg_[q2]) + wg[1][2 * q2 + 1] * bf_hi(cg_[q2]) + wg[2][2 * q2 + 1] * bf_hi(ng_[q2]) + bg[2 * q2 + 1];
                            o[2 * q2] = g0 * sigmoidf_(g0) * v0; o[2 * q2 + 1] = g1 * sigmoidf_(g1) * v1;
                        }
                        u32x4 ov; ov.x = cvt_pk_bf16(o[0], o[1]); ov.y = cvt_pk_bf16(o[2], o[3]); ov.z = cvt_pk_bf16(o[4], o[5]); ov.w = cvt_pk_bf16(o[6], o[7]);
                        *(u32x4*)(ACT + ((size_t)hf * 16384 + r) * DFF + j) = ov;
                        pv_ = cv_; pg_ = cg_; cv_ = nv_; cg_ = ng_;
                    }
                }
            }
            GRID_BAR();
        }
        { PH_INIT; MAKE_E; E.mode = 7; E.gate = MOD + (size_t)L * NB * 6144 + 5120; E.base = xo; RUN_GEMM(ACT, WDOWN, DFF, DFF, DFF, 128, 4, 1, E); }
        GRID_BAR();
    }
    {
        const int l = 2;
        PH_INIT;
        const float* nw = P.in[I_FINW];
        for (int m = gw; m < T; m += NGW) {
            f32x4* xr = (f32x4*)(xo + (size_t)m * DM) + lane; f32x4 v[4]; float s = 0.f;
#pragma unroll
            for (int j = 0; j < 4; ++j) { v[j] = xr[64 * j]; s += (v[j][0] * v[j][0] + v[j][1] * v[j][1]) + (v[j][2] * v[j][2] + v[j][3] * v[j][3]); }
            const float r = rsqrtf(wave_sum(s) * (1.0f / DM) + 1e-6f);
#pragma unroll
            for (int j = 0; j < 4; ++j) { const f32x4 w4 = *(const f32x4*)(nw + lane * 4 + 256 * j); xr[64 * j] = v[j] * r * w4; }
        }
    }
}

extern "C" void kernel_launch(void* const* d_in, const int* in_sizes, int n_in, void* d_out, int out_size, void* d_ws, size_t ws_size, hipStream_t stream) {
    static int grid = 0;
    if (grid == 0) {
        if (n_in != 29 || out_size != T * DM || ws_size < WS_END) { fprintf(stderr, "kernel_launch: unexpected shapes n_in %d out %d ws %zu (need %zu)\n", n_in, out_size, ws_size, (size_t)WS_END); grid = -1; return; }
        int dev = 0, cus = 0, per_cu = 0;
        (void)hipGetDevice(&dev); (void)hipDeviceGetAttribute(&cus, hipDeviceAttributeMultiprocessorCount, dev);
        if (hipFuncSetAttribute((const void*)mega, hipFuncAttributeMaxDynamicSharedMemorySize, LDS_BYTES) != hipSuccess) { fprintf(stderr, "kernel_launch: hipFuncSetAttribute failed\n"); grid = -1; return; }
        (void)hipOccupancyMaxActiveBlocksPerMultiprocessor(&per_cu, (const void*)mega, NTHR, LDS_BYTES);
        if (per_cu < 1) { fprintf(stderr, "kernel_launch: occupancy query says %d blocks per CU\n", per_cu); per_cu = 1; }
        (void)hipGetLastError();
        grid = cus;
    }
    if (grid < 0) return;
    Params p{};
    for (int i = 0; i < 29; ++i) p.in[i] = (const float*)d_in[i];
    p.out = (float*)d_out; p.ws = (unsigned char*)d_ws;
    void* args[] = {&p};
    hipError_t e = hipLaunchCooperativeKernel((const void*)mega, dim3(grid), dim3(NTHR), args, LDS_BYTES, stream);
    if (e != hipSuccess) fprintf(stderr, "cooperative launch failed: %s (grid %d)\n", hipGetErrorString(e), grid);
}
```

Measured before the change: 5.976 ms.

## Use a fixed per-row softmax bound from key norms; restructure norms and conv loops

```diff
diff --git a/kernel.hip b/kernel.hip
--- a/kernel.hip
+++ b/kernel.hip
@@ -17,7 +17,7 @@
 constexpr int NB = 8, SEQ = 4096, DM = 1024, T = NB * SEQ, DFF = 2816, NUP = 2 * DFF, NWAVES = 8, NTHR = 512;
 constexpr int CH = 32, NCH = SEQ / CH, KX = 768;
 constexpr size_t MiB = 1u << 20;
-constexpr size_t WS_MOD = 1 * MiB, WS_ROPE = 2 * MiB, WS_PW = 3 * MiB, WS_BB = 5 * MiB, WS_KM = 6 * MiB;
+constexpr size_t WS_KMAX = 64 * 1024, WS_MOD = 1 * MiB, WS_ROPE = 2 * MiB, WS_PW = 3 * MiB, WS_BB = 5 * MiB, WS_KM = 6 * MiB;
 constexpr size_t WS_WQKVU = 8 * MiB, WS_WG = 15 * MiB, WS_WAO = 19 * MiB, WS_WGLU = 21 * MiB, WS_WOUT = 23 * MiB, WS_WUP = 25 * MiB, WS_WDOWN = 36 * MiB;
 constexpr size_t WS_TMAT = 42 * MiB, WS_EMAT = 66 * MiB, WS_XN = 74 * MiB;
 constexpr size_t WS_Q = 138 * MiB, WS_K = 202 * MiB, WS_V = 266 * MiB, WS_UEXT = 330 * MiB, WS_XLOC = 378 * MiB, WS_SCR = 410 * MiB;
@@ -37,9 +37,10 @@
 __device__ __forceinline__ float bf_hi(unsigned w) { return __uint_as_float(w & 0xffff0000u); }
 __device__ __forceinline__ float sigmoidf_(float x) { return 1.0f / (1.0f + __expf(-x)); }
 __device__ __forceinline__ float gelu_tanh(float x) { const float z = 0.7978845608028654f * (x + 0.044715f * x * x * x); return x / (1.0f + __expf(-2.0f * z)); }
-__device__ __forceinline__ float wave_sum(float v) {
-#pragma unroll
-    for (int o = 1; o < 64; o <<= 1) v += __shfl_xor(v, o);
+__device__ __forceinline__ float shfl_xor_l(float v, int x, int lane) { return __uint_as_float((unsigned)__builtin_amdgcn_ds_bpermute((lane ^ x) << 2, (int)__float_as_uint(v))); }
+__device__ __forceinline__ float wave_sum(float v, int lane) {
+#pragma unroll
+    for (int o = 1; o < 64; o <<= 1) v += shfl_xor_l(v, o, lane);
     return v;
 }
 
@@ -223,18 +224,8 @@
 #define KSWZ(row, colB) ((row) * 128 + ((colB) ^ ((((row) >> 1) & 7) << 4)))
 #define SBAR() __builtin_amdgcn_sched_barrier(0)
 __device__ __forceinline__ int crow(int r, int hi) { return (r & 3) + 8 * (r >> 2) + 4 * hi; }
-__device__ __forceinline__ void partialSM(f32x16& p0, f32x16& p1, float& m_reg, float& mn, float& alpha) {
+__device__ __forceinline__ void partialSM(f32x16& p0, f32x16& p1, float mnC) {
     constexpr float C = SCALE * 1.4426950408889634f;
-    float pmax = p0[0];
-#pragma unroll
-    for (int r = 1; r < 16; ++r) pmax = fmaxf(pmax, p0[r]);
-#pragma unroll
-    for (int r = 0; r < 16; ++r) pmax = fmaxf(pmax, p1[r]);
-    { auto rr = __builtin_amdgcn_permlane32_swap(__float_as_uint(pmax), __float_as_uint(pmax), false, false);
-      pmax = fmaxf(__uint_as_float(rr[0]), __uint_as_float(rr[1])); }
-    if (__builtin_expect(__all(pmax - m_reg <= THR / SCALE), 1)) { mn = m_reg; alpha = 1.f; }
-    else { mn = fmaxf(m_reg, pmax); alpha = __builtin_amdgcn_exp2f((m_reg - mn) * C); m_reg = mn; }
-    const float mnC = -mn * C;
 #pragma unroll
     for (int r = 0; r < 16; ++r) p0[r] = fmaf(p0[r], C, mnC);
 #pragma unroll
@@ -242,7 +233,7 @@
 #pragma unroll
     for (int r = 0; r < 16; ++r) p0[r] = __builtin_amdgcn_exp2f(p0[r]);
 }
-__device__ __forceinline__ void finishSM(f32x16& p0, f32x16& p1, float alpha, float& l_reg, bf16x8& pa0, bf16x8& pa1, bf16x8& pa2, bf16x8& pa3) {
+__device__ __forceinline__ void finishSM(f32x16& p0, f32x16& p1, float& l_reg, bf16x8& pa0, bf16x8& pa1, bf16x8& pa2, bf16x8& pa3) {
 #pragma unroll
     for (int r = 0; r < 16; ++r) p1[r] = __builtin_amdgcn_exp2f(p1[r]);
     float ps = 0;
@@ -250,9 +241,7 @@
     for (int r = 0; r < 16; ++r) ps += p0[r];
 #pragma unroll
     for (int r = 0; r < 16; ++r) ps += p1[r];
-    { auto rr = __builtin_amdgcn_permlane32_swap(__float_as_uint(ps), __float_as_uint(ps), false, false);
-      ps = __uint_as_float(rr[0]) + __uint_as_float(rr[1]); }
-    l_reg = l_reg * alpha + ps;
+    l_reg += ps;
 #define PK4(P, BASE, OUT) do { unsigned a0 = cvt_pk_bf16(P[BASE + 0], P[BASE + 1]), a1 = cvt_pk_bf16(P[BASE + 2], P[BASE + 3]);   \
     unsigned b0 = cvt_pk_bf16(P[BASE + 4], P[BASE + 5]), b1 = cvt_pk_bf16(P[BASE + 6], P[BASE + 7]);                              \
     auto r0 = __builtin_amdgcn_permlane32_swap(a0, b0, false, false); auto r1 = __builtin_amdgcn_permlane32_swap(a1, b1, false, false); \
@@ -290,17 +279,26 @@
     pv_one<0>(o[0], vb, pa0, pa1, pa2, pa3); pv_one<1>(o[1], vb, pa0, pa1, pa2, pa3); pv_one<2>(o[2], vb, pa0, pa1, pa2, pa3); pv_one<3>(o[3], vb, pa0, pa1, pa2, pa3);
 }
 
-__device__ __forceinline__ void attn_pass(const bf16_t* __restrict__ Qb, const bf16_t* __restrict__ Kh, const bf16_t* __restrict__ Vh, f32x16 (&o)[4], float (&rli)[16], char* lds) {
+__device__ __forceinline__ void attn_pass(const bf16_t* __restrict__ Qb, const bf16_t* __restrict__ Kh, const bf16_t* __restrict__ Vh, float kmax2, f32x16 (&o)[4], float (&rli)[16], char* lds) {
     int tid = threadIdx.x; asm volatile("" : "+v"(tid));
     const int wid = tid >> 6, lane = tid & 63, r32 = lane & 31, hi = lane >> 5;
     char* V_lds = lds; char* K_lds = lds + 2 * SHM_V;
-    float* ws = (float*)(lds + 2 * SHM_V + 2 * SHM_K) + wid * 64; float* li_l = ws; float* al_l = ws + 32;
-    float m_reg = -1e30f, l_reg = 0; bf16x8 qr[4];
+    float* ws = (float*)(lds + 2 * SHM_V + 2 * SHM_K) + wid * 64; float* li_l = ws;
+    float l_reg = 0; bf16x8 qr[4];
 #pragma unroll
     for (int d = 0; d < 4; ++d) o[d] = f32x16{};
     const bf16_t* Qw = Qb + (long)(wid * QBLK + r32) * LD + hi * 8;
 #pragma unroll
     for (int d0 = 0; d0 < 4; ++d0) qr[d0] = *reinterpret_cast<const bf16x8*>(Qw + d0 * 16);
+    float mnC;
+    { float qs = 0.f;
+#pragma unroll
+      for (int d0 = 0; d0 < 4; ++d0)
+#pragma unroll
+          for (int e = 0; e < 8; ++e) { const float qv = __uint_as_float(((unsigned)(unsigned short)qr[d0][e]) << 16); qs += qv * qv; }
+      auto rr = __builtin_amdgcn_permlane32_swap(__float_as_uint(qs), __float_as_uint(qs), false, false);
+      qs = __uint_as_float(rr[0]) + __uint_as_float(rr[1]);
+      mnC = -fminf(sqrtf(qs * kmax2) * SCALE, 60.0f) * 1.4426950408889634f; }
     const int sr = tid >> 4, sc = (tid & 15) * 8, vst0 = v_st(sr, sc), vst1 = v_st(32 + sr, sc);
     const int kr = tid >> 3, kc = (tid & 7) * 8, kst = KSWZ(kr, kc * 2);
     const int vb0 = (int)(uintptr_t)V_lds + v_rd_base(lane);
@@ -309,34 +307,33 @@
     sr_[i].ks0 = *reinterpret_cast<const bf16x8*>(&Kh[(long)((k0) + kr) * LD + kc]); } while (0)
 #define SWRITE(b, i) do { *(bf16x8*)(V_lds + (b) * SHM_V + vst0) = sr_[i].vs0; *(bf16x8*)(V_lds + (b) * SHM_V + vst1) = sr_[i].vs1; *(bf16x8*)(K_lds + (b) * SHM_K + kst) = sr_[i].ks0; } while (0)
 #define SWAIT() asm volatile("s_waitcnt vmcnt(3)" ::: "memory")
-#define RESC(a) do { if (__any((a) < 1.f)) { if (hi == 0) al_l[r32] = (a); asm volatile("s_waitcnt lgkmcnt(0)" ::: "memory"); \
-    _Pragma("unroll") for (int d = 0; d < 4; ++d) _Pragma("unroll") for (int r = 0; r < 16; ++r) o[d][r] *= al_l[crow(r, hi)]; } } while (0)
-    f32x16 pA0, pA1, pB0, pB1; float mnA, mnB, alA, alB; bf16x8 pa0, pa1, pa2, pa3; const int NT = SEQ / KVBLK;
+    f32x16 pA0, pA1, pB0, pB1; bf16x8 pa0, pa1, pa2, pa3; const int NT = SEQ / KVBLK;
     constexpr int SE = 0, SO = 1;
     SLOAD(SE, 0); asm volatile("s_waitcnt vmcnt(0)" ::: "memory"); SWRITE(0, SE); __syncthreads();
-    qkt(pA0, pA1, K_lds, qr, r32, hi); partialSM(pA0, pA1, m_reg, mnA, alA);
+    qkt(pA0, pA1, K_lds, qr, r32, hi); partialSM(pA0, pA1, mnC);
     SLOAD(SO, KVBLK); SLOAD(SE, 2 * KVBLK);
     SWAIT(); SWRITE(1, SO); __syncthreads();
     for (int j = 1; j + 1 < NT; j += 2) {
         SBAR(); qkt(pB0, pB1, K_lds + SHM_K, qr, r32, hi);
-        finishSM(pA0, pA1, alA, l_reg, pa0, pa1, pa2, pa3); SBAR();
+        finishSM(pA0, pA1, l_reg, pa0, pa1, pa2, pa3); SBAR();
         SLOAD(SO, (j + 2) * KVBLK); SBAR();
-        pv_d0(o, vb0, pa0, pa1, pa2, pa3); partialSM(pB0, pB1, m_reg, mnB, alB);
+        pv_d0(o, vb0, pa0, pa1, pa2, pa3); partialSM(pB0, pB1, mnC);
         __syncthreads(); SWAIT(); SWRITE(0, SE);
-        RESC(alB); __syncthreads();
+        __syncthreads();
         SBAR(); qkt(pA0, pA1, K_lds, qr, r32, hi);
-        finishSM(pB0, pB1, alB, l_reg, pa0, pa1, pa2, pa3); SBAR();
+        finishSM(pB0, pB1, l_reg, pa0, pa1, pa2, pa3); SBAR();
         if (j + 3 < NT) SLOAD(SE, (j + 3) * KVBLK); SBAR();
-        pv_d0(o, vb0 + (int)SHM_V, pa0, pa1, pa2, pa3); partialSM(pA0, pA1, m_reg, mnA, alA);
+        pv_d0(o, vb0 + (int)SHM_V, pa0, pa1, pa2, pa3); partialSM(pA0, pA1, mnC);
         __syncthreads(); SWAIT(); SWRITE(1, SO);
-        RESC(alA); __syncthreads();
+        __syncthreads();
     }
     SBAR(); qkt(pB0, pB1, K_lds + SHM_K, qr, r32, hi);
-    finishSM(pA0, pA1, alA, l_reg, pa0, pa1, pa2, pa3); SBAR();
-    pv_d0(o, vb0, pa0, pa1, pa2, pa3); partialSM(pB0, pB1, m_reg, mnB, alB);
-    __syncthreads(); RESC(alB);
-    finishSM(pB0, pB1, alB, l_reg, pa0, pa1, pa2, pa3); SBAR();
+    finishSM(pA0, pA1, l_reg, pa0, pa1, pa2, pa3); SBAR();
+    pv_d0(o, vb0, pa0, pa1, pa2, pa3); partialSM(pB0, pB1, mnC);
+    __syncthreads();
+    finishSM(pB0, pB1, l_reg, pa0, pa1, pa2, pa3); SBAR();
     pv_d0(o, vb0 + (int)SHM_V, pa0, pa1, pa2, pa3);
+    { auto rr = __builtin_amdgcn_permlane32_swap(__float_as_uint(l_reg), __float_as_uint(l_reg), false, false); l_reg = __uint_as_float(rr[0]) + __uint_as_float(rr[1]); }
     if (hi == 0) li_l[r32] = l_reg; asm volatile("s_waitcnt lgkmcnt(0)" ::: "memory");
 #pragma unroll
     for (int r = 0; r < 16; ++r) rli[r] = __builtin_amdgcn_rcpf(li_l[crow(r, hi)]);
@@ -344,18 +341,18 @@
 #undef SLOAD
 #undef SWRITE
 #undef SWAIT
-#undef RESC
-}
-
-__device__ __forceinline__ void attn_unit(int b, int h, int qb, const bf16_t* Q, const bf16_t* K, const bf16_t* V, bf16_t* O, float* scr, float lam, float onem, const float* subw, char* lds) {
+}
+
+__device__ __forceinline__ void attn_unit(int b, int h, int qb, const bf16_t* Q, const bf16_t* K, const bf16_t* V, bf16_t* O, float* scr, const unsigned* kmax2, float lam, float onem, const float* subw, char* lds) {
     int tid = threadIdx.x; asm volatile("" : "+v"(tid));
     const int wid = tid >> 6, lane = tid & 63, r32 = lane & 31, hi = lane >> 5;
+    asm volatile("" : "+s"(Q), "+s"(K), "+s"(V), "+s"(O), "+s"(scr), "+s"(kmax2), "+s"(subw));
     const size_t rowbase = (size_t)b * SEQ;
     f32x16 o[4]; float rli[16];
 #pragma unroll 1
     for (int pass = 0; pass < 2; ++pass) {
         const int sub = 2 * h + pass;
-        attn_pass(Q + (rowbase + (size_t)qb * 256) * LD + sub * 64, K + rowbase * LD + sub * 64, V + rowbase * LD + h * 128, o, rli, lds);
+        attn_pass(Q + (rowbase + (size_t)qb * 256) * LD + sub * 64, K + rowbase * LD + sub * 64, V + rowbase * LD + h * 128, __uint_as_float(kmax2[b * 16 + sub]), o, rli, lds);
         int t2 = tid; asm volatile("" : "+v"(t2));
         const int lane2 = t2 & 63, r32b = lane2 & 31, hib = lane2 >> 5, wid2 = t2 >> 6;
         float* sp = scr + (size_t)t2 * 64;
@@ -377,7 +374,7 @@
 #pragma unroll
             for (int r = 0; r < 16; ++r) {
 #pragma unroll
-                for (int x = 1; x < 32; x <<= 1) ss[r] += __shfl_xor(ss[r], x);
+                for (int x = 1; x < 32; x <<= 1) ss[r] += shfl_xor_l(ss[r], x, lane2);
                 ss[r] = rsqrtf(ss[r] * (1.0f / 128.0f) + 1e-5f) * onem; }
             bf16_t* Ow = O + (rowbase + (size_t)qb * 256 + wid2 * QBLK + 4 * hib) * LD + h * 128 + r32b;
 #pragma unroll
@@ -404,6 +401,31 @@
         u32x4 o; o.x = cvt_pk_bf16(s[0 * 33], s[1 * 33]); o.y = cvt_pk_bf16(s[2 * 33], s[3 * 33]); o.z = cvt_pk_bf16(s[4 * 33], s[5 * 33]); o.w = cvt_pk_bf16(s[6 * 33], s[7 * 33]);
         *(u32x4*)(WT + (size_t)(n0 + n) * K + k0 + 8 * c) = o; }
     asm volatile("s_waitcnt lgkmcnt(0)" ::: "memory");
+}
+
+__device__ __forceinline__ void norm_rows(const float* xin, const float* nw, const float* mod_l, int mod_off, bf16_t* XN, float* fout, int gw, int NGW, int lane) {
+    for (int m0 = gw; m0 < T; m0 += 2 * NGW) {
+        const int m1 = m0 + NGW;
+        const bool has1 = m1 < T; const int m1c = has1 ? m1 : m0;
+        const f32x4* x0 = (const f32x4*)(xin + (size_t)m0 * DM) + lane; const f32x4* x1 = (const f32x4*)(xin + (size_t)m1c * DM) + lane;
+        f32x4 v[2][4]; float s0 = 0.f, s1 = 0.f;
+#pragma unroll
+        for (int j = 0; j < 4; ++j) { v[0][j] = x0[64 * j]; v[1][j] = x1[64 * j]; }
+#pragma unroll
+        for (int j = 0; j < 4; ++j) { s0 += (v[0][j][0] * v[0][j][0] + v[0][j][1] * v[0][j][1]) + (v[0][j][2] * v[0][j][2] + v[0][j][3] * v[0][j][3]);
+                                      s1 += (v[1][j][0] * v[1][j][0] + v[1][j][1] * v[1][j][1]) + (v[1][j][2] * v[1][j][2] + v[1][j][3] * v[1][j][3]); }
+        const float r0 = rsqrtf(wave_sum(s0, lane) * (1.0f / DM) + 1e-6f), r1 = rsqrtf(wave_sum(s1, lane) * (1.0f / DM) + 1e-6f);
+#pragma unroll
+        for (int k = 0; k < 2; ++k) {
+            if (k == 1 && !has1) break;
+            const int m = k == 0 ? m0 : m1; const float r = k == 0 ? r0 : r1;
+#pragma unroll
+            for (int j = 0; j < 4; ++j) { const int col = lane * 4 + 256 * j; const f32x4 w4 = *(const f32x4*)(nw + col);
+                if (mod_l) { const float* md = mod_l + (size_t)(m >> 12) * 6144 + mod_off; const f32x4 sh = *(const f32x4*)(md + col), sc = *(const f32x4*)(md + 1024 + col);
+                    const f32x4 hv = v[k][j] * r * w4 * (sc + 1.0f) + sh; u32x2 w; w.x = cvt_pk_bf16(hv[0], hv[1]); w.y = cvt_pk_bf16(hv[2], hv[3]); *(u32x2*)(XN + (size_t)m * DM + col) = w; }
+                else *(f32x4*)(fout + (size_t)m * DM + col) = v[k][j] * r * w4; }
+        }
+    }
 }
 
 #define XB_TMO      128
@@ -466,17 +488,17 @@
     extern __shared__ __attribute__((aligned(16))) unsigned char lds_raw[];
     cg::grid_group grid = cg::this_grid();
     LAS unsigned char* lds = (LAS unsigned char*)lds_raw;
-    const int G = gridDim.x, bx = blockIdx.x; const int vcu = (G % 8 == 0) ? (bx % 8) * (G / 8) + bx / 8 : bx;
-    const int NGW = G * NWAVES; const long NGT = (long)G * NTHR;
+    const int G0 = gridDim.x, bx0 = blockIdx.x;
     float* xo = P.out;
-    { unsigned* bw = (unsigned*)P.ws; if (bx == 0) for (int i = threadIdx.x; i < XCD_BAR_WORDS; i += NTHR) __hip_atomic_store(bw + i, 0u, __ATOMIC_RELAXED, __HIP_MEMORY_SCOPE_AGENT);
+    { unsigned* bw = (unsigned*)P.ws; if (bx0 == 0) for (int i = threadIdx.x; i < XCD_BAR_WORDS; i += NTHR) __hip_atomic_store(bw + i, 0u, __ATOMIC_RELAXED, __HIP_MEMORY_SCOPE_AGENT);
       if (threadIdx.x < 2) ((volatile LAS unsigned*)(lds + LDS_BYTES - 64))[threadIdx.x] = 0u; }
     __threadfence();
     grid.sync();
     XcdBarrier xbar; xbar.bar = (unsigned*)P.ws; xbar.x = xb_xcc_id(); xbar.st = (volatile LAS unsigned*)(lds + LDS_BYTES - 64);
     if (threadIdx.x == 0) (void)xb_add(&xbar.bar[XB_XCNT(xbar.x)], 1u);
 #define GRID_BAR() xcd_barrier(xbar)
-#define PH_INIT unsigned char* ws = P.ws; int tid = threadIdx.x; int L = l; asm volatile("" : "+s"(ws), "+v"(tid), "+s"(L)); \
+#define PH_INIT unsigned char* ws = P.ws; int tid = threadIdx.x; int L = l; int G = G0, bx = bx0; asm volatile("" : "+s"(ws), "+s"(L), "+s"(G), "+s"(bx)); asm volatile("" : "+v"(tid)); \
+    const int vcu = (G % 8 == 0) ? (bx % 8) * (G / 8) + bx / 8 : bx; const int NGW = G * NWAVES; const long NGT = (long)G * NTHR; (void)NGW; (void)NGT; \
     const int lane = tid & 63, wave = __builtin_amdgcn_readfirstlane(tid >> 6); const int gw = vcu * NWAVES + wave; const long gtid = (long)vcu * NTHR + tid; (void)lane; (void)gw; (void)gtid; \
     float* MOD = (float*)(ws + WS_MOD); float* ROPE = (float*)(ws + WS_ROPE); f32x2* PW = (f32x2*)(ws + WS_PW); f32x2* BB = (f32x2*)(ws + WS_BB); float* KM = (float*)(ws + WS_KM); \
     bf16_t* WQKVU = (bf16_t*)(ws + WS_WQKVU); bf16_t* WG = (bf16_t*)(ws + WS_WG); bf16_t* WAO = (bf16_t*)(ws + WS_WAO); bf16_t* WGLU = (bf16_t*)(ws + WS_WGLU); \
@@ -554,16 +576,8 @@
         {
             PH_INIT;
             const float* xin = (L == 0) ? P.in[I_X] : xo; const float* nw = P.in[I_N1W] + L * DM;
-            for (int m = gw; m < T; m += NGW) {
-                const int b = m >> 12; const f32x4* xr = (const f32x4*)(xin + (size_t)m * DM) + lane; f32x4 v[4]; float s = 0.f;
-#pragma unroll
-                for (int j = 0; j < 4; ++j) { v[j] = xr[64 * j]; s += (v[j][0] * v[j][0] + v[j][1] * v[j][1]) + (v[j][2] * v[j][2] + v[j][3] * v[j][3]); }
-                const float r = rsqrtf(wave_sum(s) * (1.0f / DM) + 1e-6f);
-                const float* md = MOD + ((size_t)L * NB + b) * 6144;
-#pragma unroll
-                for (int j = 0; j < 4; ++j) { const int col = lane * 4 + 256 * j; const f32x4 w4 = *(const f32x4*)(nw + col), sh = *(const f32x4*)(md + col), sc = *(const f32x4*)(md + 1024 + col);
-                    const f32x4 hv = v[j] * r * w4 * (sc + 1.0f) + sh; u32x2 w; w.x = cvt_pk_bf16(hv[0], hv[1]); w.y = cvt_pk_bf16(hv[2], hv[3]); *(u32x2*)(XN + (size_t)m * DM + col) = w; }
-            }
+            norm_rows(xin, nw, MOD + (size_t)L * NB * 6144, 0, XN, nullptr, gw, NGW, lane);
+            if (gtid < 128) ((unsigned*)(ws + WS_KMAX))[gtid] = 0u;
             for (long i = gtid; i < 2 * 32 * 32 * 256; i += NGT) {
                 const int ni = (int)(i & 15), no = (int)((i >> 4) & 15), tau = (int)((i >> 8) & 31), dg = (int)(i >> 13);
                 const float* cre = P.in[I_SCRE] + (((size_t)L * 64 + dg) * 16 + no) * 64; const float* cim = P.in[I_SCIM] + (((size_t)L * 64 + dg) * 16 + no) * 64;
@@ -598,6 +612,23 @@
         {
             PH_INIT;
             const float* dsk = P.in[I_SD] + L * 512;
+            { LAS float* red = (LAS float*)lds; unsigned* kmx = (unsigned*)(ws + WS_KMAX);
+              for (int blk = vcu; blk < T / 128; blk += G) {
+                  float mx = 0.f;
+#pragma unroll 4
+                  for (int k = 0; k < 16; ++k) { const int m = blk * 128 + wave * 16 + k; const u32x4* kp = (const u32x4*)(KB + (size_t)m * DM + lane * 16); const u32x4 a = kp[0], b2 = kp[1]; float ss = 0.f;
+#pragma unroll
+                      for (int q = 0; q < 4; ++q) { ss += bf_lo(a[q]) * bf_lo(a[q]) + bf_hi(a[q]) * bf_hi(a[q]) + bf_lo(b2[q]) * bf_lo(b2[q]) + bf_hi(b2[q]) * bf_hi(b2[q]); }
+                      ss += shfl_xor_l(ss, 1, lane); ss += shfl_xor_l(ss, 2, lane); mx = fmaxf(mx, ss); }
+                  __syncthreads();
+                  if ((lane & 3) == 0) red[wave * 16 + (lane >> 2)] = mx;
+                  __syncthreads();
+                  if (tid < 16) { float m2 = red[tid];
+#pragma unroll
+                      for (int w = 1; w < NWAVES; ++w) m2 = fmaxf(m2, red[w * 16 + tid]);
+                      __hip_atomic_fetch_max(kmx + (blk >> 5) * 16 + tid, __float_as_uint(m2), __ATOMIC_RELAXED, __HIP_MEMORY_SCOPE_AGENT); }
+              }
+              __syncthreads(); }
             for (long i = gtid; i < 32 * 512 * 64; i += NGT) {
                 const int k8 = (int)(i & 63), n = (int)((i >> 6) & 511), g = (int)(i >> 15); const int t = n >> 4, no = n & 15, s = k8 >> 1, ni0 = (k8 & 1) * 8;
                 float o[8];
@@ -622,22 +653,25 @@
                 float xr = 0.f, xi = 0.f;
                 const float* xl = XLOC + ((size_t)g * (NB * NCH) + b * NCH) * 256 + dir * 128 + p;
                 bf16_t* ue = UEXT + ((size_t)g * (NB * NCH) + b * NCH) * KX + 512 + dir * 128 + p;
-#pragma unroll 4
-                for (int cc = 0; cc < NCH; ++cc) {
-                    const int c = dir == 0 ? cc : NCH - 1 - cc;
-                    const float lr = xl[(size_t)c * 256], li = xl[(size_t)c * 256 + 64];
-                    ue[(size_t)c * KX] = (bf16_t)(cvt_pk_bf16(xr, 0.f) & 0xffffu); ue[(size_t)c * KX + 64] = (bf16_t)(cvt_pk_bf16(xi, 0.f) & 0xffffu);
-                    const float nr = al.x * xr - al.y * xi + lr, nim = al.x * xi + al.y * xr + li; xr = nr; xi = nim;
+#pragma unroll 1
+                for (int cb0 = 0; cb0 < NCH; cb0 += 16) {
+                    float lr[16], li[16];
+#pragma unroll
+                    for (int q = 0; q < 16; ++q) { const int c = dir == 0 ? cb0 + q : NCH - 1 - cb0 - q; lr[q] = xl[(size_t)c * 256]; li[q] = xl[(size_t)c * 256 + 64]; }
+#pragma unroll
+                    for (int q = 0; q < 16; ++q) { const int c = dir == 0 ? cb0 + q : NCH - 1 - cb0 - q;
+                        ue[(size_t)c * KX] = (bf16_t)(cvt_pk_bf16(xr, 0.f) & 0xffffu); ue[(size_t)c * KX + 64] = (bf16_t)(cvt_pk_bf16(xi, 0.f) & 0xffffu);
+                        const float nr = al.x * xr - al.y * xi + lr[q], nim = al.x * xi + al.y * xr + li[q]; xr = nr; xi = nim; }
                 }
             }
         }
         GRID_BAR();
         {
             PH_INIT;
-            float s1 = wave_sum(P.in[I_LQ1][L * 64 + lane] * P.in[I_LK1][L * 64 + lane]), s2 = wave_sum(P.in[I_LQ2][L * 64 + lane] * P.in[I_LK2][L * 64 + lane]);
+            float s1 = wave_sum(P.in[I_LQ1][L * 64 + lane] * P.in[I_LK1][L * 64 + lane], lane), s2 = wave_sum(P.in[I_LQ2][L * 64 + lane] * P.in[I_LK2][L * 64 + lane], lane);
             const float lam = expf(s1) - expf(s2) + lambda_init;
             for (int i = 0; i < 4; ++i) { const int u = i * G + vcu; if (u >= 1024) break; const int bh = u >> 4, qb = u & 15;
-                att::attn_unit(bh >> 3, bh & 7, qb, QB, KB, VB, QB, SCR + (size_t)bx * 32768, lam, 1.0f - lambda_init, P.in[I_SUBW] + L * 128, (char*)lds_raw); }
+                att::attn_unit(bh >> 3, bh & 7, qb, QB, KB, VB, QB, SCR + (size_t)bx * 32768, (const unsigned*)(ws + WS_KMAX), lam, 1.0f - lambda_init, P.in[I_SUBW] + L * 128, (char*)lds_raw); }
             __syncthreads();
         }
         { PH_INIT; MAKE_E; E.mode = 3; RUN_GEMM(UEXT, TMAT, KX, KX, KX, 4, 2, 32, E); }
@@ -653,16 +687,7 @@
         {
             PH_INIT;
             const float* nw = P.in[I_N2W] + L * DM;
-            for (int m = gw; m < T; m += NGW) {
-                const int b = m >> 12; const f32x4* xr = (const f32x4*)(xo + (size_t)m * DM) + lane; f32x4 v[4]; float s = 0.f;
-#pragma unroll
-                for (int j = 0; j < 4; ++j) { v[j] = xr[64 * j]; s += (v[j][0] * v[j][0] + v[j][1] * v[j][1]) + (v[j][2] * v[j][2] + v[j][3] * v[j][3]); }
-                const float r = rsqrtf(wave_sum(s) * (1.0f / DM) + 1e-6f);
-                const float* md = MOD + ((size_t)L * NB + b) * 6144 + 3072;
-#pragma unroll
-                for (int j = 0; j < 4; ++j) { const int col = lane * 4 + 256 * j; const f32x4 w4 = *(const f32x4*)(nw + col), sh = *(const f32x4*)(md + col), sc = *(const f32x4*)(md + 1024 + col);
-                    const f32x4 hv = v[j] * r * w4 * (sc + 1.0f) + sh; u32x2 w; w.x = cvt_pk_bf16(hv[0], hv[1]); w.y = cvt_pk_bf16(hv[2], hv[3]); *(u32x2*)(XN + (size_t)m * DM + col) = w; }
-            }
+            norm_rows(xo, nw, MOD + (size_t)L * NB * 6144, 3072, XN, nullptr, gw, NGW, lane);
         }
         GRID_BAR();
 #pragma unroll 1
@@ -672,34 +697,37 @@
             {
                 PH_INIT;
                 const float* cw = P.in[I_CONVW] + (size_t)L * 3 * NUP; const float* cb = P.in[I_CONVB] + (size_t)L * NUP;
-                for (long it = gtid; it < 1024L * 352; it += NGT) {
-                    const int rb = (int)(it / 352), jc = (int)(it % 352), j = jc * 8, r0 = rb * 16;
+                for (long it = gtid; it < 2048L * 352; it += NGT) {
+                    const int rb = (int)(it / 352), jc = (int)(it % 352), j = jc * 8, r0 = rb * 8;
+                    const u32x4 z4 = (u32x4){0u, 0u, 0u, 0u};
+                    u32x4 rv[10], rg[10];
+                    const bf16_t* up0 = UPH + (size_t)r0 * NUP + j;
+                    if ((r0 & (SEQ - 1)) != 0) { rv[0] = *(const u32x4*)(up0 - NUP); rg[0] = *(const u32x4*)(up0 - NUP + DFF); } else { rv[0] = z4; rg[0] = z4; }
+#pragma unroll
+                    for (int q = 0; q < 8; ++q) { rv[q + 1] = *(const u32x4*)(up0 + (size_t)q * NUP); rg[q + 1] = *(const u32x4*)(up0 + (size_t)q * NUP + DFF); }
+                    if (((r0 + 8) & (SEQ - 1)) != 0) { rv[9] = *(const u32x4*)(up0 + (size_t)8 * NUP); rg[9] = *(const u32x4*)(up0 + (size_t)8 * NUP + DFF); } else { rv[9] = z4; rg[9] = z4; }
                     float wv[3][8], wg[3][8], bv[8], bg[8];
 #pragma unroll
-                    for (int k = 0; k < 3; ++k)
-#pragma unroll
-                        for (int q = 0; q < 8; ++q) { wv[k][q] = cw[k * NUP + j + q]; wg[k][q] = cw[k * NUP + DFF + j + q]; }
-#pragma unroll
-                    for (int q = 0; q < 8; ++q) { bv[q] = cb[j + q]; bg[q] = cb[DFF + j + q]; }
-                    u32x4 pv_, pg_, cv_, cg_, nv_, ng_;
-                    const u32x4 z4 = (u32x4){0u, 0u, 0u, 0u};
-                    if ((r0 & (SEQ - 1)) != 0) { pv_ = *(const u32x4*)(UPH + (size_t)(r0 - 1) * NUP + j); pg_ = *(const u32x4*)(UPH + (size_t)(r0 - 1) * NUP + DFF + j); } else { pv_ = z4; pg_ = z4; }
-                    cv_ = *(const u32x4*)(UPH + (size_t)r0 * NUP + j); cg_ = *(const u32x4*)(UPH + (size_t)r0 * NUP + DFF + j);
-#pragma unroll 1
-                    for (int r = r0; r < r0 + 16; ++r) {
-                        if (((r + 1) & (SEQ - 1)) != 0) { nv_ = *(const u32x4*)(UPH + (size_t)(r + 1) * NUP + j); ng_ = *(const u32x4*)(UPH + (size_t)(r + 1) * NUP + DFF + j); } else { nv_ = z4; ng_ = z4; }
+                    for (int k = 0; k < 3; ++k) { const f32x4 a0 = *(const f32x4*)(cw + k * NUP + j), a1 = *(const f32x4*)(cw + k * NUP + j + 4), g0 = *(const f32x4*)(cw + k * NUP + DFF + j), g1 = *(const f32x4*)(cw + k * NUP + DFF + j + 4);
+#pragma unroll
+                        for (int q = 0; q < 4; ++q) { wv[k][q] = a0[q]; wv[k][q + 4] = a1[q]; wg[k][q] = g0[q]; wg[k][q + 4] = g1[q]; } }
+                    { const f32x4 a0 = *(const f32x4*)(cb + j), a1 = *(const f32x4*)(cb + j + 4), g0 = *(const f32x4*)(cb + DFF + j), g1 = *(const f32x4*)(cb + DFF + j + 4);
+#pragma unroll
+                      for (int q = 0; q < 4; ++q) { bv[q] = a0[q]; bv[q + 4] = a1[q]; bg[q] = g0[q]; bg[q + 4] = g1[q]; } }
+                    bf16_t* ao = ACT + ((size_t)hf * 16384 + r0) * DFF + j;
+#pragma unroll
+                    for (int r = 0; r < 8; ++r) {
                         float o[8];
 #pragma unroll
                         for (int q2 = 0; q2 < 4; ++q2) {
-                            const float v0 = wv[0][2 * q2] * bf_lo(pv_[q2]) + wv[1][2 * q2] * bf_lo(cv_[q2]) + wv[2][2 * q2] * bf_lo(nv_[q2]) + bv[2 * q2];
-                            const float v1 = wv[0][2 * q2 + 1] * bf_hi(pv_[q2]) + wv[1][2 * q2 + 1] * bf_hi(cv_[q2]) + wv[2][2 * q2 + 1] * bf_hi(nv_[q2]) + bv[2 * q2 + 1];
-                            const float g0 = wg[0][2 * q2] * bf_lo(pg_[q2]) + wg[1][2 * q2] * bf_lo(cg_[q2]) + wg[2][2 * q2] * bf_lo(ng_[q2]) + bg[2 * q2];
-                            const float g1 = wg[0][2 * q2 + 1] * bf_hi(pg_[q2]) + wg[1][2 * q2 + 1] * bf_hi(cg_[q2]) + wg[2][2 * q2 + 1] * bf_hi(ng_[q2]) + bg[2 * q2 + 1];
+                            const float v0 = wv[0][2 * q2] * bf_lo(rv[r][q2]) + wv[1][2 * q2] * bf_lo(rv[r + 1][q2]) + wv[2][2 * q2] * bf_lo(rv[r + 2][q2]) + bv[2 * q2];
+                            const float v1 = wv[0][2 * q2 + 1] * bf_hi(rv[r][q2]) + wv[1][2 * q2 + 1] * bf_hi(rv[r + 1][q2]) + wv[2][2 * q2 + 1] * bf_hi(rv[r + 2][q2]) + bv[2 * q2 + 1];
+                            const float g0 = wg[0][2 * q2] * bf_lo(rg[r][q2]) + wg[1][2 * q2] * bf_lo(rg[r + 1][q2]) + wg[2][2 * q2] * bf_lo(rg[r + 2][q2]) + bg[2 * q2];
+                            const float g1 = wg[0][2 * q2 + 1] * bf_hi(rg[r][q2]) + wg[1][2 * q2 + 1] * bf_hi(rg[r + 1][q2]) + wg[2][2 * q2 + 1] * bf_hi(rg[r + 2][q2]) + bg[2 * q2 + 1];
                             o[2 * q2] = g0 * sigmoidf_(g0) * v0; o[2 * q2 + 1] = g1 * sigmoidf_(g1) * v1;
                         }
                         u32x4 ov; ov.x = cvt_pk_bf16(o[0], o[1]); ov.y = cvt_pk_bf16(o[2], o[3]); ov.z = cvt_pk_bf16(o[4], o[5]); ov.w = cvt_pk_bf16(o[6], o[7]);
-                        *(u32x4*)(ACT + ((size_t)hf * 16384 + r) * DFF + j) = ov;
-                        pv_ = cv_; pg_ = cg_; cv_ = nv_; cg_ = ng_;
+                        *(u32x4*)(ao + (size_t)r * DFF) = ov;
                     }
                 }
             }
@@ -712,14 +740,7 @@
         const int l = 2;
         PH_INIT;
         const float* nw = P.in[I_FINW];
-        for (int m = gw; m < T; m += NGW) {
-            f32x4* xr = (f32x4*)(xo + (size_t)m * DM) + lane; f32x4 v[4]; float s = 0.f;
-#pragma unroll
-            for (int j = 0; j < 4; ++j) { v[j] = xr[64 * j]; s += (v[j][0] * v[j][0] + v[j][1] * v[j][1]) + (v[j][2] * v[j][2] + v[j][3] * v[j][3]); }
-            const float r = rsqrtf(wave_sum(s) * (1.0f / DM) + 1e-6f);
-#pragma unroll
-            for (int j = 0; j < 4; ++j) { const f32x4 w4 = *(const f32x4*)(nw + lane * 4 + 256 * j); xr[64 * j] = v[j] * r * w4; }
-        }
+        norm_rows(xo, nw, nullptr, 0, nullptr, xo, gw, NGW, lane);
     }
 }
 
```

Result: faster. 5.819 ms (-2.6%).
